# Performance work log

Hardware: AMD Instinct MI355X
Metric: run time of the kernel (lower is better)

The kernel has to match this reference:

```python
"""Hybrid chunk-causal streaming-encoder trunk, DEPTH consecutive residual layers.

Inputs : x (BATCH, SEQ, D_MODEL) float32 plus all learned parameters (per-layer stacks).
Output : (BATCH, SEQ, D_MODEL), the residual stream after DEPTH layers, with the meta tokens dropped.

The 16 learned meta tokens are prepended, so the working length is L = N_META + SEQ.
Even layers: pre-RMSNorm -> ONE combined input projection whose columns are split between
  [RG-LRU recurrent branch | RG-LRU GeLU gate | FoX q | FoX k | FoX v | FoX forget logits].
  The head-group outputs are concatenated and passed through ONE output projection. Then pre-RMSNorm -> SwiGLU.
Odd layers : pre-RMSNorm -> multi-scale retention (chunkwise-recurrent form, chunk-causal), then pre-RMSNorm -> SwiGLU.
"""
import jax, jax.numpy as jnp
from jax import lax

D_MODEL = 4096
BATCH = 4
SEQ = 4096
DEPTH = 2

CHUNK = 64
N_META = 16
Q_BLOCK = 128
RMS_EPS = 1e-6

LRU_WIDTH = D_MODEL // 2
LRU_BLOCKS = 16
LRU_BLOCK_DIM = LRU_WIDTH // LRU_BLOCKS
CONV_WIDTH = 4
LRU_C = 8.0
FOX_HEADS = 16
FOX_HEAD_DIM = (D_MODEL // 2) // FOX_HEADS
FOX_WIDTH = FOX_HEADS * FOX_HEAD_DIM
AB_IN = 2 * LRU_WIDTH + 3 * FOX_WIDTH + FOX_HEADS
AB_MIX = LRU_WIDTH + FOX_WIDTH

RET_HEADS = 16
RET_QK_DIM = D_MODEL // RET_HEADS
RET_V_DIM = 2 * D_MODEL // RET_HEADS
RET_QK_WIDTH = RET_HEADS * RET_QK_DIM
RET_V_WIDTH = RET_HEADS * RET_V_DIM
RET_IN = 2 * RET_QK_WIDTH + 2 * RET_V_WIDTH
ROPE_BASE = 10000.0

D_FF = -(-8 * D_MODEL // (3 * 256)) * 256

N_EVEN = (DEPTH + 1) // 2
N_ODD = DEPTH // 2


def rms_norm(x, g):
    xf = x.astype(jnp.float32)
    y = xf * lax.rsqrt(jnp.mean(xf * xf, axis=-1, keepdims=True) + RMS_EPS)
    return (y * g.astype(jnp.float32)).astype(x.dtype)


def swiglu(x, w_gate, w_up, w_down):
    return (jax.nn.silu(x @ w_gate) * (x @ w_up)) @ w_down


def causal_depthwise_conv(x, w, b):
    L = x.shape[1]
    K = w.shape[0]
    xp = jnp.pad(x, ((0, 0), (K - 1, 0), (0, 0)))
    y = b
    for j in range(K):
        y = y + xp[:, j:j + L] * w[j]
    return y


def rg_lru(x, w_a, b_a, w_x, b_x, lam):
    Bsz, L, C = x.shape
    xb = x.reshape(Bsz, L, LRU_BLOCKS, LRU_BLOCK_DIM)
    r = jax.nn.sigmoid(jnp.einsum('blnc,ncd->blnd', xb, w_a).reshape(Bsz, L, C) + b_a)
    i = jax.nn.sigmoid(jnp.einsum('blnc,ncd->blnd', xb, w_x).reshape(Bsz, L, C) + b_x)
    log_a = -LRU_C * jax.nn.softplus(-lam.astype(jnp.float32)) * r.astype(jnp.float32)
    a = jnp.exp(log_a)
    gated_x = jnp.sqrt(-jnp.expm1(2.0 * log_a)) * (i * x).astype(jnp.float32)

    def combine(p, q):
        a1, b1 = p
        a2, b2 = q
        return a1 * a2, a2 * b1 + b2

    _, h = lax.associative_scan(combine, (a, gated_x), axis=1)
    return h.astype(x.dtype)


def forgetting_attention(q, k, v, f_logit):
    Bsz, L, H, Dh = q.shape
    log_f = jax.nn.log_sigmoid(f_logit.astype(jnp.float32))
    cum = jnp.cumsum(log_f, axis=1).transpose(0, 2, 1)
    n_blocks = -(-L // Q_BLOCK)
    pad = n_blocks * Q_BLOCK - L
    qp = jnp.pad(q, ((0, 0), (0, pad), (0, 0), (0, 0)))
    cq = jnp.pad(cum, ((0, 0), (0, 0), (0, pad)))
    scale = Dh ** -0.5
    key_pos = jnp.arange(L)

    def block(i):
        start = i * Q_BLOCK
        qb = lax.dynamic_slice_in_dim(qp, start, Q_BLOCK, axis=1)
        cb = lax.dynamic_slice_in_dim(cq, start, Q_BLOCK, axis=2)
        s = jnp.einsum('bqhd,bkhd->bhqk', qb, k).astype(jnp.float32) * scale
        s = s + cb[..., None] - cum[:, :, None, :]
        qpos = start + jnp.arange(Q_BLOCK)
        s = jnp.where(key_pos[None, :] <= qpos[:, None], s, -jnp.inf)
        p = jax.nn.softmax(s, axis=-1).astype(v.dtype)
        return jnp.einsum('bhqk,bkhd->bqhd', p, v)

    out = lax.map(block, jnp.arange(n_blocks))
    out = out.transpose(1, 0, 2, 3, 4).reshape(Bsz, n_blocks * Q_BLOCK, H, Dh)
    return out[:, :L]


def lru_fox_mixer(h, w_in, b_f, conv_w, conv_b, w_a, b_a, w_x, b_x, lam, q_norm, k_norm, w_out):
    Bsz, L, _ = h.shape
    z = h @ w_in
    cuts = [LRU_WIDTH, 2 * LRU_WIDTH, 2 * LRU_WIDTH + FOX_WIDTH,
            2 * LRU_WIDTH + 2 * FOX_WIDTH, 2 * LRU_WIDTH + 3 * FOX_WIDTH]
    x_lru, gate, q, k, v, f = jnp.split(z, cuts, axis=-1)
    x_lru = causal_depthwise_conv(x_lru, conv_w, conv_b)
    y_lru = rg_lru(x_lru, w_a, b_a, w_x, b_x, lam) * jax.nn.gelu(gate)
    q = rms_norm(q.reshape(Bsz, L, FOX_HEADS, FOX_HEAD_DIM), q_norm)
    k = rms_norm(k.reshape(Bsz, L, FOX_HEADS, FOX_HEAD_DIM), k_norm)
    v = v.reshape(Bsz, L, FOX_HEADS, FOX_HEAD_DIM)
    y_fox = forgetting_attention(q, k, v, f + b_f).reshape(Bsz, L, FOX_WIDTH)
    return jnp.concatenate([y_lru, y_fox.astype(y_lru.dtype)], axis=-1) @ w_out


def rotary(x, pos):
    half = x.shape[-1] // 2
    inv = ROPE_BASE ** (-jnp.arange(half, dtype=jnp.float32) / half)
    ang = pos[:, None].astype(jnp.float32) * inv[None, :]
    cos = jnp.cos(ang)[None, :, None, :]
    sin = jnp.sin(ang)[None, :, None, :]
    xf = x.astype(jnp.float32)
    x1, x2 = xf[..., :half], xf[..., half:]
    return jnp.concatenate([x1 * cos - x2 * sin, x1 * sin + x2 * cos], axis=-1).astype(x.dtype)


def retention_mixer(h, w_in, ret_norm, w_out):
    Bsz, L, _ = h.shape
    z = h @ w_in
    q, k, v, g = jnp.split(z, [RET_QK_WIDTH, 2 * RET_QK_WIDTH, 2 * RET_QK_WIDTH + RET_V_WIDTH], axis=-1)
    pos = jnp.arange(L)
    q = rotary(q.reshape(Bsz, L, RET_HEADS, RET_QK_DIM), pos)
    k = rotary(k.reshape(Bsz, L, RET_HEADS, RET_QK_DIM), pos) * (RET_QK_DIM ** -0.5)
    v = v.reshape(Bsz, L, RET_HEADS, RET_V_DIM)
    lead = (-N_META) % CHUNK
    padw = ((0, 0), (lead, 0), (0, 0), (0, 0))
    Lp = L + lead
    n_chunks = Lp // CHUNK

    def to_chunks(t):
        return jnp.pad(t, padw).reshape(Bsz, n_chunks, CHUNK, RET_HEADS, -1).transpose(1, 0, 3, 2, 4)

    qc, kc, vc = to_chunks(q), to_chunks(k), to_chunks(v)
    log_gamma = jnp.log(1.0 - 2.0 ** (-5.0 - jnp.arange(RET_HEADS, dtype=jnp.float32)))
    idx = jnp.arange(CHUNK, dtype=jnp.float32)
    intra_decay = jnp.exp(log_gamma[:, None, None] * jnp.abs(idx[:, None] - idx[None, :]))
    q_decay = jnp.exp(log_gamma[:, None] * (idx + 1.0))[..., None]
    k_decay = jnp.exp(log_gamma[:, None] * (CHUNK - 1.0 - idx))[..., None]
    chunk_decay = jnp.exp(log_gamma * CHUNK)[:, None, None]

    def step(S, inp):
        qb, kb, vb = inp
        s = jnp.einsum('bhcd,bhmd->bhcm', qb, kb) * intra_decay
        o = jnp.einsum('bhcm,bhme->bhce', s, vb) + jnp.einsum('bhcd,bhde->bhce', qb * q_decay, S)
        S = S * chunk_decay + jnp.einsum('bhmd,bhme->bhde', kb * k_decay, vb)
        return S, o

    S0 = jnp.zeros((Bsz, RET_HEADS, RET_QK_DIM, RET_V_DIM), jnp.float32)
    _, o = lax.scan(step, S0, (qc, kc, vc))
    o = o.transpose(1, 0, 3, 2, 4).reshape(Bsz, Lp, RET_HEADS, RET_V_DIM)[:, lead:]
    o = rms_norm(o, ret_norm.reshape(RET_HEADS, RET_V_DIM)).reshape(Bsz, L, RET_V_WIDTH).astype(h.dtype)
    return (jax.nn.silu(g) * o) @ w_out


def setup_inputs(seed: int = 0) -> dict:
    key = jax.random.key(seed)
    ks = jax.random.split(key, 24)
    f32 = jnp.float32

    def nrm(k, shape, fan_in):
        return jax.random.normal(k, shape, f32) * (fan_in ** -0.5)

    def gain(k, shape):
        return 1.0 + 0.01 * jax.random.normal(k, shape, f32)

    def small(k, shape):
        return 0.01 * jax.random.normal(k, shape, f32)

    a0 = jax.random.uniform(ks[11], (N_EVEN, LRU_WIDTH), f32, 0.9, 0.999)
    p = a0 ** (1.0 / LRU_C)
    lam = jnp.log(p) - jnp.log1p(-p)
    return {
        "x": jax.random.normal(ks[0], (BATCH, SEQ, D_MODEL), f32),
        "meta_tokens": jax.random.normal(ks[1], (N_META, D_MODEL), f32),
        "ab_norm": gain(ks[2], (N_EVEN, D_MODEL)),
        "ab_w_in": nrm(ks[3], (N_EVEN, D_MODEL, AB_IN), D_MODEL),
        "ab_b_f": 2.0 + 0.1 * jax.random.normal(ks[4], (N_EVEN, FOX_HEADS), f32),
        "ab_conv_w": nrm(ks[5], (N_EVEN, CONV_WIDTH, LRU_WIDTH), CONV_WIDTH),
        "ab_conv_b": small(ks[6], (N_EVEN, LRU_WIDTH)),
        "ab_w_a": nrm(ks[7], (N_EVEN, LRU_BLOCKS, LRU_BLOCK_DIM, LRU_BLOCK_DIM), LRU_BLOCK_DIM),
        "ab_b_a": small(ks[8], (N_EVEN, LRU_WIDTH)),
        "ab_w_x": nrm(ks[9], (N_EVEN, LRU_BLOCKS, LRU_BLOCK_DIM, LRU_BLOCK_DIM), LRU_BLOCK_DIM),
        "ab_b_x": small(ks[10], (N_EVEN, LRU_WIDTH)),
        "ab_lambda": lam,
        "ab_q_norm": gain(ks[12], (N_EVEN, FOX_HEAD_DIM)),
        "ab_k_norm": gain(ks[13], (N_EVEN, FOX_HEAD_DIM)),
        "ab_w_out": nrm(ks[14], (N_EVEN, AB_MIX, D_MODEL), AB_MIX),
        "c_norm": gain(ks[15], (N_ODD, D_MODEL)),
        "c_w_in": nrm(ks[16], (N_ODD, D_MODEL, RET_IN), D_MODEL),
        "c_ret_norm": gain(ks[17], (N_ODD, RET_V_WIDTH)),
        "c_w_out": nrm(ks[18], (N_ODD, RET_V_WIDTH, D_MODEL), RET_V_WIDTH),
        "ffn_norm": gain(ks[19], (DEPTH, D_MODEL)),
        "ffn_w_gate": nrm(ks[20], (DEPTH, D_MODEL, D_FF), D_MODEL),
        "ffn_w_up": nrm(ks[21], (DEPTH, D_MODEL, D_FF), D_MODEL),
        "ffn_w_down": nrm(ks[22], (DEPTH, D_FF, D_MODEL), D_FF),
    }


def reference(x, meta_tokens, ab_norm, ab_w_in, ab_b_f, ab_conv_w, ab_conv_b, ab_w_a, ab_b_a,
              ab_w_x, ab_b_x, ab_lambda, ab_q_norm, ab_k_norm, ab_w_out, c_norm, c_w_in,
              c_ret_norm, c_w_out, ffn_norm, ffn_w_gate, ffn_w_up, ffn_w_down):
    Bsz = x.shape[0]
    meta = jnp.broadcast_to(meta_tokens[None].astype(x.dtype), (Bsz, N_META, D_MODEL))
    h = jnp.concatenate([meta, x], axis=1)
    for layer in range(DEPTH):
        j = layer // 2
        if layer % 2 == 0:
            h = h + lru_fox_mixer(rms_norm(h, ab_norm[j]), ab_w_in[j], ab_b_f[j], ab_conv_w[j],
                                  ab_conv_b[j], ab_w_a[j], ab_b_a[j], ab_w_x[j], ab_b_x[j],
                                  ab_lambda[j], ab_q_norm[j], ab_k_norm[j], ab_w_out[j])
        else:
            h = h + retention_mixer(rms_norm(h, c_norm[j]), c_w_in[j], c_ret_norm[j], c_w_out[j])
        h = h + swiglu(rms_norm(h, ffn_norm[layer]), ffn_w_gate[layer], ffn_w_up[layer], ffn_w_down[layer])
    return h[:, N_META:]
```

## Files before the change

kernel.hip:

```cpp
#include <hip/hip_runtime.h>
#include <cstdio>
#include <cstdint>
#ifndef MK_PER_PHASE
#define MK_PER_PHASE 0
#endif
constexpr int DM = 4096, NB = 4, SEQ = 4096, NMETA = 16, LSEQ = NMETA + SEQ;
constexpr int MTOK = NB * SEQ;
constexpr int MMETA = MTOK;
constexpr int MP = 65 * 256;
constexpr int LRU_W = 2048, FOX_H = 16, FOX_D = 128, AB_IN = 10256, AB_Z = 10240;
constexpr int RET_H = 16, RET_QK = 256, RET_V = 512, RET_IN = 24576, RET_VW = 8192;
constexpr int DFF = 11008;
constexpr float RMS_EPS = 1e-6f;
namespace pg8 {
#define PG8_LAS __attribute__((address_space(3)))
typedef unsigned short bf16_t;
typedef short bf16x8 __attribute__((ext_vector_type(8)));
typedef float f32x4 __attribute__((ext_vector_type(4)));
typedef unsigned u32x4 __attribute__((ext_vector_type(4)));
constexpr int BM = 256, BK = 64, HALF = 128, HTB = HALF * BK * 2  , STAGE_BYTES = 8 * HTB, NXCD = 8, WGM = 8;

__host__ __device__ __forceinline__ int lds_byte(int r, int c) { const int st = (r >> 4) * 2 + (c >> 5), rr = r & 15, cc = c & 31, ob = rr * 64 + cc * 2; return st * 1024 + (ob ^ (((ob >> 9) & 1) << 5)); }
__host__ __device__ __forceinline__ void stage_rc(int b, int& R, int& C) { const int st = b / 1024, sb = b % 1024, swz = sb ^ (((sb >> 9) & 1) << 5); R = (st >> 1) * 16 + swz / 64; C = (st & 1) * 32 + (swz % 64) / 2; }
__host__ __device__ __forceinline__ int perm32(int rho) { const int n = rho >> 4, i = rho & 15; return 8 * (i >> 2) + 4 * n + (i & 3); }

struct Unit { int pm, pn, kb, kn; };
struct Gemm { const bf16_t* A; const bf16_t* Bt; int M, N, K; };

struct StaticOrder {
    int nM, nN, nwg, G, c, ntk;
    __host__ __device__ void init(int M, int N, int K, int G_, int c_) { nM = M / BM; nN = N / BM; nwg = nM * nN; G = G_; c = c_; ntk = K / BK; }
    __host__ __device__ bool next(int i, Unit& u) const {
        const long L = (long)i * G + c; if (L >= nwg) return false;
        int wgid = (int)L; { const int q = nwg / NXCD, r = nwg % NXCD, xcd = wgid % NXCD, off = wgid / NXCD; wgid = (xcd < r ? xcd * (q + 1) : r * (q + 1) + (xcd - r) * q) + off; }
        const int nig = WGM * nN, gid = wgid / nig, fm = gid * WGM, gsz = (nM - fm) < WGM ? (nM - fm) : WGM;
        u.pm = fm + ((wgid % nig) % gsz); u.pn = (wgid % nig) / gsz; u.kb = 0; u.kn = ntk; return true;
    }
    __device__ __forceinline__ void a_ready(const Unit&) const {}
    __device__ __forceinline__ void done(const Unit&) const {}
};

struct SplitMetaOrder : StaticOrder {
    int nreg, nsplit; unsigned* ticket; volatile PG8_LAS unsigned* flag;
    __device__ void init2(int N, int K, int G_, int c_, unsigned* ticket_, volatile PG8_LAS unsigned* flag_) { init(64 * BM, N, K, G_, c_); nreg = nwg; nsplit = 16; ticket = ticket_; flag = flag_; }
    __device__ bool next(int i, Unit& u) const {
        const long L = (long)i * G + c;
        if (L < nreg) return StaticOrder::next(i, u);
        const int x = (int)(L - nreg); if (x >= nsplit * nN) return false;
        const int s = x % nsplit; u.pm = 64; u.pn = x / nsplit;
        const int base = (ntk / 2) / nsplit, rem = (ntk / 2) % nsplit;
        u.kb = 2 * (s * base + (s < rem ? s : rem)); u.kn = 2 * (base + (s < rem ? 1 : 0)); return true;
    }
    __device__ __forceinline__ void a_ready(const Unit&) const {}
    __device__ __forceinline__ void done(const Unit& u) const {
        if (u.pm == 64) { asm volatile("s_waitcnt vmcnt(0)" ::: "memory");
            if ((threadIdx.x & 63) == 0) { const unsigned old = __hip_atomic_fetch_add(ticket, 1u, __ATOMIC_RELAXED, __HIP_MEMORY_SCOPE_AGENT); if (old + 1u == (unsigned)(nsplit * nN * 8)) flag[0] = 1u; } }
    }
};
__device__ __forceinline__ unsigned cvt_pk_bf16(float lo, float hi) { unsigned r; asm volatile("v_cvt_pk_bf16_f32 %0, %1, %2" : "=v"(r) : "v"(lo), "v"(hi)); return r; }
__device__ __forceinline__ u32x4 pack8(const f32x4 a, const f32x4 b) { u32x4 w; w.x = cvt_pk_bf16(a[0], a[1]); w.y = cvt_pk_bf16(a[2], a[3]); w.z = cvt_pk_bf16(b[0], b[1]); w.w = cvt_pk_bf16(b[2], b[3]); return w; }
__device__ __forceinline__ float row_rstd(const float* ssq, int r) { return 1.0f / sqrtf(ssq[r] * (1.0f / 4096.0f) + RMS_EPS); }

struct EpiIn0 {
    static constexpr bool PERM = true, AFTER_DRAIN = false;
    bf16_t* Z; float* F; const float* ssq;
    __device__ __forceinline__ void operator()(const f32x4 (&acc)[2][2][4][2], const Unit& u, int wr, int wc, int fr, int fq) const {
        const int row0 = u.pm * BM + wr * 64 + fr;
        if (u.pn < 40) {
            const int col0 = u.pn * BM + wc * 32 + 8 * fq;
#pragma unroll
            for (int ai = 0; ai < 2; ++ai)
#pragma unroll
                for (int m = 0; m < 4; ++m) { const int r = row0 + ai * HALF + m * 16; const float rs = row_rstd(ssq, r); bf16_t* rowp = Z + (size_t)r * AB_Z + col0;
#pragma unroll
                    for (int bj = 0; bj < 2; ++bj) *(u32x4*)(rowp + bj * HALF) = pack8(acc[ai][bj][m][0] * rs, acc[ai][bj][m][1] * rs); }
        } else if (wc == 0 && fq < 2) {
#pragma unroll
            for (int ai = 0; ai < 2; ++ai)
#pragma unroll
                for (int m = 0; m < 4; ++m) { const int r = row0 + ai * HALF + m * 16; const float rs = row_rstd(ssq, r); float* fp = F + (size_t)r * 16 + 8 * fq;
                    *(f32x4*)(fp) = acc[ai][0][m][0] * rs; *(f32x4*)(fp + 4) = acc[ai][0][m][1] * rs; }
        }
    }
};
struct EpiRes {
    static constexpr bool PERM = true, AFTER_DRAIN = false;
    float* Htok; float* Hmeta; bf16_t* XB; float* ssq_out; int K_TILES;
    __device__ __forceinline__ void operator()(const f32x4 (&acc)[2][2][4][2], const Unit& u, int wr, int wc, int fr, int fq) const {
        const int row0 = u.pm * BM + wr * 64 + fr, col0 = u.pn * BM + wc * 32 + 8 * fq;
        if (u.pm == MTOK / BM && u.kn != K_TILES) {
            if (wr == 0) {
#pragma unroll
                for (int m = 0; m < 4; ++m) { float* hp = Hmeta + (size_t)(m * 16 + fr) * DM + col0;
#pragma unroll
                    for (int bj = 0; bj < 2; ++bj)
#pragma unroll
                        for (int n = 0; n < 2; ++n)
#pragma unroll
                            for (int j = 0; j < 4; ++j) atomicAdd(hp + bj * HALF + 4 * n + j, acc[0][bj][m][n][j]); } }
            return; }
        float* H = u.pm < MTOK / BM ? Htok : Hmeta - (size_t)MTOK * DM;
#pragma unroll
        for (int ai = 0; ai < 2; ++ai)
#pragma unroll
            for (int m = 0; m < 4; ++m) { const int r = row0 + ai * HALF + m * 16; float* hp = H + (size_t)r * DM + col0; bf16_t* xp = XB + (size_t)r * DM + col0; float s = 0.f;
#pragma unroll
                for (int bj = 0; bj < 2; ++bj) { const f32x4 v0 = *(const f32x4*)(hp + bj * HALF) + acc[ai][bj][m][0], v1 = *(const f32x4*)(hp + bj * HALF + 4) + acc[ai][bj][m][1];
                    *(f32x4*)(hp + bj * HALF) = v0; *(f32x4*)(hp + bj * HALF + 4) = v1; *(u32x4*)(xp + bj * HALF) = pack8(v0, v1);
                    s += (v0[0] * v0[0] + v0[1] * v0[1]) + (v0[2] * v0[2] + v0[3] * v0[3]) + (v1[0] * v1[0] + v1[1] * v1[1]) + (v1[2] * v1[2] + v1[3] * v1[3]); }
                s += __shfl_xor(s, 16); s += __shfl_xor(s, 32);
                if (fq == 0) atomicAdd(ssq_out + r, s);
                asm volatile("" ::: "memory"); }
    }
};
struct EpiFinal {
    static constexpr bool PERM = true, AFTER_DRAIN = false;
    float* OUT;
    __device__ __forceinline__ void operator()(const f32x4 (&acc)[2][2][4][2], const Unit& u, int wr, int wc, int fr, int fq) const {
        const int row0 = u.pm * BM + wr * 64 + fr, col0 = u.pn * BM + wc * 32 + 8 * fq;
#pragma unroll
        for (int ai = 0; ai < 2; ++ai)
#pragma unroll
            for (int m = 0; m < 4; ++m) { const int r = row0 + ai * HALF + m * 16; float* op = OUT + (size_t)r * DM + col0; const float* hp = op;
#pragma unroll
                for (int bj = 0; bj < 2; ++bj) { const f32x4 v0 = *(const f32x4*)(hp + bj * HALF) + acc[ai][bj][m][0], v1 = *(const f32x4*)(hp + bj * HALF + 4) + acc[ai][bj][m][1];
                    *(f32x4*)(op + bj * HALF) = v0; *(f32x4*)(op + bj * HALF + 4) = v1; }
                asm volatile("" ::: "memory"); }
    }
};
struct EpiGU {
    static constexpr bool PERM = true, AFTER_DRAIN = false;
    bf16_t* HID; const float* ssq;
    __device__ __forceinline__ void operator()(const f32x4 (&acc)[2][2][4][2], const Unit& u, int wr, int wc, int fr, int fq) const {
        const int row0 = u.pm * BM + wr * 64 + fr, col0 = u.pn * HALF + wc * 32 + 8 * fq;
#pragma unroll
        for (int ai = 0; ai < 2; ++ai)
#pragma unroll
            for (int m = 0; m < 4; ++m) { const int r = row0 + ai * HALF + m * 16; const float rs = row_rstd(ssq, r); f32x4 o[2];
#pragma unroll
                for (int n = 0; n < 2; ++n)
#pragma unroll
                    for (int j = 0; j < 4; ++j) { const float g = acc[ai][0][m][n][j] * rs, uu = acc[ai][1][m][n][j] * rs;
                        o[n][j] = g * uu * __builtin_amdgcn_rcpf(1.0f + __expf(-g)); }
                *(u32x4*)(HID + (size_t)r * DFF + col0) = pack8(o[0], o[1]); }
    }
};
struct EpiIn1 {
    static constexpr bool PERM = true, AFTER_DRAIN = false;
    bf16_t* Z; const float* ssq;
    __device__ __forceinline__ void operator()(const f32x4 (&acc)[2][2][4][2], const Unit& u, int wr, int wc, int fr, int fq) const {
        const int row0 = u.pm * BM + wr * 64 + fr, col0 = u.pn * BM + wc * 32 + 8 * fq;
        if (u.pn < 32) {
            const float sc = u.pn < 16 ? 1.0f : 0.0625f;
            float inv[2][4];
#pragma unroll
            for (int n = 0; n < 2; ++n)
#pragma unroll
                for (int j = 0; j < 4; ++j) inv[n][j] = exp2f(-(float)(wc * 32 + 8 * fq + 4 * n + j) * (13.287712379549449f / 128.0f));
#pragma unroll
            for (int ai = 0; ai < 2; ++ai)
#pragma unroll
                for (int m = 0; m < 4; ++m) { const int r = row0 + ai * HALF + m * 16; const float rs = row_rstd(ssq, r) * sc;
                    const float t = (float)(r < MTOK ? NMETA + (r & (SEQ - 1)) : ((r - MTOK) & 15));
                    f32x4 o1[2], o2[2];
#pragma unroll
                    for (int n = 0; n < 2; ++n)
#pragma unroll
                        for (int j = 0; j < 4; ++j) { const float x1 = acc[ai][0][m][n][j] * rs, x2 = acc[ai][1][m][n][j] * rs;
                            const float ang = t * inv[n][j]; float rev = ang * 0.15915494309189535f; rev = rev - floorf(rev);
                            const float c = __builtin_amdgcn_cosf(rev), s = __builtin_amdgcn_sinf(rev);
                            o1[n][j] = x1 * c - x2 * s; o2[n][j] = x1 * s + x2 * c; }
                    bf16_t* rowp = Z + (size_t)r * RET_IN + col0;
                    *(u32x4*)(rowp) = pack8(o1[0], o1[1]); *(u32x4*)(rowp + HALF) = pack8(o2[0], o2[1]); }
        } else {
#pragma unroll
            for (int ai = 0; ai < 2; ++ai)
#pragma unroll
                for (int m = 0; m < 4; ++m) { const int r = row0 + ai * HALF + m * 16; const float rs = row_rstd(ssq, r); bf16_t* rowp = Z + (size_t)r * RET_IN + col0;
#pragma unroll
                    for (int bj = 0; bj < 2; ++bj) *(u32x4*)(rowp + bj * HALF) = pack8(acc[ai][bj][m][0] * rs, acc[ai][bj][m][1] * rs); }
        }
    }
};

template <class Epi, class Sched, bool ALIGN_EPI = false, bool SP2 = false>
__device__ __forceinline__ void gemm_phase(PG8_LAS unsigned char* lds, const Gemm g, const Sched& S, const Epi& E) {
    const int tid = threadIdx.x, wid = __builtin_amdgcn_readfirstlane(tid >> 6), lane = tid & 63, wr = wid >> 2, wc = wid & 3, fr = lane & 15, fq = lane >> 4;
    const int K = g.K; int nt;
    unsigned voffA[2], voffB[2];
#pragma unroll
    for (int i = 0; i < 2; ++i) { int R, C; stage_rc(tid * 16 + i * 8192, R, C); const int Rb = Epi::PERM ? ((R & ~31) + perm32(R & 31)) : R;
        voffA[i] = (unsigned)(R * K + C) * 2u; voffB[i] = (unsigned)(Rb * K + C) * 2u; }
    const size_t kstep = (size_t)(BK * 2);
    const size_t hstep = (size_t)HALF * K * 2;
    const size_t tstep = 2 * hstep;
    const unsigned ldsw = (unsigned)wid * 1024u;
    const int aoff = lds_byte(wr * 64 + fr, fq * 8), boff = lds_byte(wc * 32 + fr, fq * 8);
#define PG8_SA(b, h) (((b) * 2 + (h)) * HTB)
#define PG8_SB(b, h) ((4 + (b) * 2 + (h)) * HTB)
#define PG8_STAGE(bufoff, gbase, voff) do { _Pragma("unroll") for (int _i = 0; _i < 2; ++_i) \
        __builtin_amdgcn_global_load_lds((const unsigned*)((const char*)(gbase) + (voff)[_i]), (PG8_LAS unsigned*)(lds + (bufoff) + ldsw + _i * 8192), 16, 0, 0); } while (0)
#define PG8_LDA(dst, b, h) do { _Pragma("unroll") for (int m = 0; m < 4; ++m) _Pragma("unroll") for (int k = 0; k < 2; ++k) dst[m][k] = *(const PG8_LAS bf16x8*)(lds + PG8_SA(b, h) + aoff + m * 2048 + k * 1024); } while (0)
#define PG8_LDB(dst, b, h) do { _Pragma("unroll") for (int n = 0; n < 2; ++n) _Pragma("unroll") for (int k = 0; k < 2; ++k) dst[n][k] = *(const PG8_LAS bf16x8*)(lds + PG8_SB(b, h) + boff + n * 2048 + k * 1024); } while (0)
#define PG8_MMA(ai, bj, At, Bt) do { __builtin_amdgcn_s_setprio(1); _Pragma("unroll") for (int m = 0; m < 4; ++m) _Pragma("unroll") for (int n = 0; n < 2; ++n) _Pragma("unroll") for (int k = 0; k < 2; ++k) \
        acc[ai][bj][m][n] = __builtin_amdgcn_mfma_f32_16x16x32_bf16(Bt[n][k], At[m][k], acc[ai][bj][m][n], 0, 0, 0); __builtin_amdgcn_s_setprio(0); } while (0)
#define PG8_WAIT_V(n) asm volatile("s_waitcnt vmcnt(" #n ")" ::: "memory")
#define PG8_WAIT_L(n) asm volatile("s_waitcnt lgkmcnt(" #n ")" ::: "memory")
#define PG8_BAR __builtin_amdgcn_s_barrier()
#define PG8_SCHED __builtin_amdgcn_sched_barrier(0)
    Unit cur, nxt; int ui = 0;
    if (!S.next(0, cur)) return;
    nt = cur.kn;
    f32x4 acc[2][2][4][2];
#pragma unroll
    for (int a = 0; a < 2; ++a)
#pragma unroll
        for (int b = 0; b < 2; ++b)
#pragma unroll
            for (int m = 0; m < 4; ++m)
#pragma unroll
                for (int n = 0; n < 2; ++n) acc[a][b][m][n] = (f32x4){0.f, 0.f, 0.f, 0.f};
    bf16x8 At[4][2], B0[2][2], B1[2][2];
    const char* cA = (const char*)g.A + (size_t)cur.pm * tstep + (size_t)cur.kb * kstep; const char* cB = (const char*)g.Bt + (size_t)cur.pn * tstep + (size_t)cur.kb * kstep;
    S.a_ready(cur);
    if constexpr (SP2) {
        PG8_STAGE(PG8_SB(0, 0), cB, voffB); PG8_STAGE(PG8_SB(0, 1), cB + hstep, voffB); PG8_STAGE(PG8_SA(0, 0), cA, voffA); PG8_STAGE(PG8_SA(0, 1), cA + hstep, voffA);
        if (wr == 1) PG8_BAR;
        PG8_WAIT_V(2); PG8_BAR;
        PG8_STAGE(PG8_SB(1, 0), cB + kstep, voffB); PG8_STAGE(PG8_SA(1, 0), cA + kstep, voffA); PG8_STAGE(PG8_SB(1, 1), cB + hstep + kstep, voffB);
        PG8_WAIT_V(6); PG8_BAR;
    } else {
        PG8_STAGE(PG8_SB(0, 0), cB, voffB); PG8_STAGE(PG8_SA(0, 0), cA, voffA); PG8_STAGE(PG8_SB(0, 1), cB + hstep, voffB); PG8_STAGE(PG8_SA(0, 1), cA + hstep, voffA);
        if (wr == 1) PG8_BAR;
        PG8_WAIT_V(4); PG8_BAR;
        PG8_STAGE(PG8_SB(1, 0), cB + kstep, voffB); PG8_STAGE(PG8_SA(1, 0), cA + kstep, voffA); PG8_STAGE(PG8_SB(1, 1), cB + hstep + kstep, voffB);
        PG8_WAIT_V(6); PG8_BAR;
    }
    for (;;) {
        const bool has_next = S.next(ui + 1, nxt);
        const char* nA = has_next ? (const char*)g.A + (size_t)nxt.pm * tstep + (size_t)nxt.kb * kstep : cA; const char* nB = has_next ? (const char*)g.Bt + (size_t)nxt.pn * tstep + (size_t)nxt.kb * kstep : cB;
        for (int t = 0; t < nt; t += 2) {
            const bool last = (t == nt - 2);
            const char* a1 = cA + (size_t)(t + 1) * kstep;
            const char* a2 = last ? nA : cA + (size_t)(t + 2) * kstep; const char* b2 = last ? nB : cB + (size_t)(t + 2) * kstep;
            const char* a3 = a2 + kstep; const char* b3 = b2 + kstep;
            if (last && has_next) S.a_ready(nxt);
            if constexpr (SP2) {
            PG8_LDB(B0, 0, 0); PG8_LDB(B1, 0, 1); PG8_SCHED; PG8_LDA(At, 0, 0); PG8_STAGE(PG8_SA(1, 1), a1 + hstep, voffA);
            PG8_WAIT_V(8); PG8_WAIT_L(0); PG8_BAR; PG8_MMA(0, 0, At, B0); PG8_MMA(0, 1, At, B1); PG8_BAR; PG8_SCHED;
            PG8_LDA(At, 0, 1); PG8_STAGE(PG8_SB(0, 0), b2, voffB); PG8_STAGE(PG8_SB(0, 1), b2 + hstep, voffB); PG8_STAGE(PG8_SA(0, 0), a2, voffA);
            PG8_WAIT_V(8); PG8_WAIT_L(0); PG8_BAR; PG8_MMA(1, 0, At, B0); PG8_MMA(1, 1, At, B1); PG8_BAR; PG8_SCHED;
            PG8_LDB(B0, 1, 0); PG8_LDB(B1, 1, 1); PG8_SCHED; PG8_LDA(At, 1, 0); PG8_STAGE(PG8_SA(0, 1), a2 + hstep, voffA);
            PG8_WAIT_V(8); PG8_WAIT_L(0); PG8_BAR; PG8_MMA(0, 0, At, B0); PG8_MMA(0, 1, At, B1); PG8_BAR; PG8_SCHED;
            PG8_LDA(At, 1, 1); PG8_STAGE(PG8_SB(1, 0), b3, voffB); PG8_STAGE(PG8_SB(1, 1), b3 + hstep, voffB); PG8_STAGE(PG8_SA(1, 0), a3, voffA);
            PG8_WAIT_V(8); PG8_WAIT_L(0); PG8_BAR; PG8_MMA(1, 0, At, B0); PG8_MMA(1, 1, At, B1); PG8_BAR; PG8_SCHED;
            } else {
            PG8_LDB(B0, 0, 0); PG8_SCHED; PG8_LDA(At, 0, 0); PG8_STAGE(PG8_SA(1, 1), a1 + hstep, voffA);
            PG8_WAIT_L(8); PG8_BAR; PG8_WAIT_L(0); PG8_MMA(0, 0, At, B0); PG8_BAR; PG8_SCHED;
            PG8_LDB(B1, 0, 1); PG8_STAGE(PG8_SB(0, 0), b2, voffB);
            PG8_BAR; PG8_WAIT_L(0); PG8_MMA(0, 1, At, B1); PG8_BAR;
            PG8_LDA(At, 0, 1); PG8_STAGE(PG8_SA(0, 0), a2, voffA);
            PG8_BAR; PG8_WAIT_L(0); PG8_MMA(1, 0, At, B0); PG8_BAR; PG8_SCHED;
            PG8_STAGE(PG8_SB(0, 1), b2 + hstep, voffB);
            PG8_WAIT_V(6); PG8_BAR; PG8_MMA(1, 1, At, B1); PG8_BAR;
            PG8_LDB(B0, 1, 0); PG8_SCHED; PG8_LDA(At, 1, 0); PG8_STAGE(PG8_SA(0, 1), a2 + hstep, voffA);
            PG8_WAIT_L(8); PG8_BAR; PG8_WAIT_L(0); PG8_MMA(0, 0, At, B0); PG8_BAR; PG8_SCHED;
            PG8_LDB(B1, 1, 1); PG8_STAGE(PG8_SB(1, 0), b3, voffB);
            PG8_BAR; PG8_WAIT_L(0); PG8_MMA(0, 1, At, B1); PG8_BAR;
            PG8_LDA(At, 1, 1); PG8_STAGE(PG8_SA(1, 0), a3, voffA);
            PG8_BAR; PG8_WAIT_L(0); PG8_MMA(1, 0, At, B0); PG8_BAR; PG8_SCHED;
            PG8_STAGE(PG8_SB(1, 1), b3 + hstep, voffB);
            PG8_WAIT_V(6); PG8_BAR; PG8_MMA(1, 1, At, B1); PG8_BAR;
            }
        }
        if constexpr (ALIGN_EPI) { if (wr == 0) PG8_BAR; }
        if constexpr (!Epi::AFTER_DRAIN) { E(acc, cur, wr, wc, fr, fq); S.done(cur); }
        if (!has_next) break;
#pragma unroll
        for (int a = 0; a < 2; ++a)
#pragma unroll
            for (int b = 0; b < 2; ++b)
#pragma unroll
                for (int m = 0; m < 4; ++m)
#pragma unroll
                    for (int n = 0; n < 2; ++n) acc[a][b][m][n] = (f32x4){0.f, 0.f, 0.f, 0.f};
        cur = nxt; cA = nA; cB = nB; ++ui; nt = cur.kn;
        if constexpr (ALIGN_EPI) { if (wr == 1) PG8_BAR; }
    }
    PG8_WAIT_V(0);
    if constexpr (!ALIGN_EPI) { if (wr == 0) PG8_BAR; }
    PG8_BAR;
    if constexpr (Epi::AFTER_DRAIN) { E.fused(acc, cur, wr, wc, fr, fq, lds, wid, lane); S.done(cur); }
#undef PG8_SA
#undef PG8_SB
#undef PG8_STAGE
#undef PG8_LDA
#undef PG8_LDB
#undef PG8_MMA
#undef PG8_WAIT_V
#undef PG8_WAIT_L
#undef PG8_BAR
#undef PG8_SCHED
}
}

constexpr size_t MiB = 1u << 20;
constexpr size_t WS_CTL = 0, CTL_ZERO_BYTES = 2 * MiB;
constexpr size_t WS_SSQ1 = 64 * 1024, WS_SSQ2 = 192 * 1024, WS_SSQ3 = 320 * 1024, WS_SSQO = 512 * 1024;
constexpr size_t WS_SSQ0 = 2 * MiB;
constexpr size_t WS_FBUF = 2 * MiB + 512 * 1024;
constexpr size_t WS_HMETA = 4 * MiB;
constexpr size_t WS_WIN0 = 8 * MiB, WS_WOUT0 = 90 * MiB, WS_WGU0 = 122 * MiB, WS_WD0 = 294 * MiB, WS_WIN1 = 380 * MiB, WS_WOUT1 = 572 * MiB, WS_WGU1 = 636 * MiB, WS_WD1 = 808 * MiB;
constexpr size_t WS_WAT = 894 * MiB, WS_WXT = WS_WAT + 512 * 1024;
constexpr size_t WS_XB = 896 * MiB, WS_Z = 1026 * MiB, WS_END = 1806 * MiB;
constexpr size_t WS_Y0 = WS_Z + 400 * MiB;
constexpr size_t WS_Y1 = 8 * MiB;
static_assert(WS_SSQO + (size_t)MP * 16 * 4 <= CTL_ZERO_BYTES && WS_FBUF + (size_t)MP * 16 * 4 <= WS_HMETA && WS_HMETA + (size_t)256 * DM * 4 <= WS_WIN0, "ctl map");
static_assert(WS_WIN0 + (size_t)41 * 256 * DM * 2 <= WS_WOUT0 && WS_WGU0 + (size_t)2 * DFF * DM * 2 <= WS_WD0 && WS_WD0 + (size_t)DM * DFF * 2 <= WS_WIN1 && WS_WIN1 + (size_t)RET_IN * DM * 2 <= WS_WOUT1, "weight map");
static_assert(WS_WOUT1 + (size_t)DM * RET_VW * 2 <= WS_WGU1 && WS_WGU1 + (size_t)2 * DFF * DM * 2 <= WS_WD1 && WS_WD1 + (size_t)DM * DFF * 2 <= WS_WAT, "weight map 2");
static_assert(WS_XB + (size_t)MP * DM * 2 <= WS_Z && WS_Z + (size_t)MP * RET_IN * 2 <= WS_END && WS_Z + (size_t)MP * AB_Z * 2 <= WS_Y0 && WS_Z + (size_t)MP * DFF * 2 <= WS_Y0 && WS_Y0 + (size_t)MP * DM * 2 <= WS_END && WS_Y1 + (size_t)MP * RET_VW * 2 <= WS_WD0, "activation map");
constexpr int CW_TMO = 0, CW_Q2 = 64, CW_TK3 = 256, CW_TK5 = 320, CW_BAR = 4096;
constexpr int RING_BYTES = 131072;
constexpr int LDS_BYTES = 147456;
constexpr int MISC_OFF = LDS_BYTES - 256;
constexpr int NWAVES = 8, NTHREADS = 512;
constexpr int NPHASES = 12;

#define GAS __attribute__((address_space(1)))
#define LAS __attribute__((address_space(3)))
typedef unsigned short bf16;
typedef unsigned v4u __attribute__((ext_vector_type(4)));
typedef unsigned v2u __attribute__((ext_vector_type(2)));
typedef float f32x4 __attribute__((ext_vector_type(4)));
typedef short bf16x8 __attribute__((ext_vector_type(8)));
typedef short bf16x4 __attribute__((ext_vector_type(4)));
typedef GAS unsigned gu32;
#define RLX_AGENT __ATOMIC_RELAXED, __HIP_MEMORY_SCOPE_AGENT
#define LDS_WAIT() asm volatile("s_waitcnt lgkmcnt(0)" ::: "memory")
#define VM_WAIT() asm volatile("s_waitcnt vmcnt(0)" ::: "memory")
__device__ __forceinline__ unsigned f2bf(float f) { unsigned u = __builtin_bit_cast(unsigned, f); return (u + 0x7fffu + ((u >> 16) & 1u)) >> 16; }
__device__ __forceinline__ unsigned pk2(float lo, float hi) { return pg8::cvt_pk_bf16(lo, hi); }
__device__ __forceinline__ float bflo(unsigned w) { return __builtin_bit_cast(float, w << 16); }
__device__ __forceinline__ float bfhi(unsigned w) { return __builtin_bit_cast(float, w & 0xffff0000u); }
__device__ __forceinline__ float bf2f(unsigned short h) { return __builtin_bit_cast(float, (unsigned)h << 16); }
__device__ __forceinline__ void unpack8(const v4u w, float (&f)[8]) { f[0] = bflo(w.x); f[1] = bfhi(w.x); f[2] = bflo(w.y); f[3] = bfhi(w.y); f[4] = bflo(w.z); f[5] = bfhi(w.z); f[6] = bflo(w.w); f[7] = bfhi(w.w); }
__device__ __forceinline__ v4u pack8f(const float (&f)[8]) { v4u w; w.x = pk2(f[0], f[1]); w.y = pk2(f[2], f[3]); w.z = pk2(f[4], f[5]); w.w = pk2(f[6], f[7]); return w; }
__device__ __forceinline__ int row_of(int b, int t) { return t < NMETA ? MMETA + NMETA * b + t : b * SEQ + (t - NMETA); }
__device__ __forceinline__ f32x4 mfma16(bf16x8 a, bf16x8 b, f32x4 c) { return __builtin_amdgcn_mfma_f32_16x16x32_bf16(a, b, c, 0, 0, 0); }

#define XB_TMO      128
#define XB_XCNT(j)  (256  + 64 * (j))
#define XB_XSUB(j)  (1280 + 64 * (j))
#define XB_XGEN(j)  (2304 + 64 * (j))
#define XB_TOP      3328
#define XB_TOPGEN   3392
#define XCD_BAR_WORDS 3456
#define XB_SPIN_CAP (1u << 22)

__device__ __forceinline__ unsigned xb_ld(unsigned* p)              { return __hip_atomic_load(p, __ATOMIC_RELAXED, __HIP_MEMORY_SCOPE_AGENT); }
__device__ __forceinline__ unsigned xb_add(unsigned* p, unsigned v) { return __hip_atomic_fetch_add(p, v, __ATOMIC_RELAXED, __HIP_MEMORY_SCOPE_AGENT); }
__device__ __forceinline__ unsigned xb_xcc_id() { return (unsigned)__builtin_amdgcn_s_getreg((3 << 11) | 20) & 0xFu; }
#define XB_SPIN(cond, bar) do { unsigned _sp = 0; while (cond) { __builtin_amdgcn_s_sleep(1); \
    if ((++_sp & 255u) == 0u) { if (xb_ld(&(bar)[XB_TMO])) break; if (_sp > XB_SPIN_CAP) { atomicAdd(&(bar)[XB_TMO], 1u); break; } } } } while (0)

struct XcdBarrier {
    unsigned* bar; unsigned x;
    volatile LAS unsigned* st;
};
__device__ __forceinline__ XcdBarrier xcd_barrier_post(unsigned* bar, volatile LAS unsigned* st) {
    XcdBarrier b; b.bar = bar; b.x = xb_xcc_id(); b.st = st;
    if (threadIdx.x == 0) (void)xb_add(&bar[XB_XCNT(b.x)], 1u);
    return b;
}
__device__ __forceinline__ void xcd_barrier_complete(unsigned* bar, unsigned x, unsigned& nloc, unsigned& nx) {
    const unsigned G = gridDim.x * gridDim.y * gridDim.z;
    unsigned sum, cnt, mine, sp = 0u;
    for (;;) {
        sum = 0u; cnt = 0u; mine = 0u;
#pragma unroll
        for (unsigned j = 0; j < 16; ++j) { const unsigned c = xb_ld(&bar[XB_XCNT(j)]); sum += c; cnt += (c > 0u) ? 1u : 0u; mine = (j == x) ? c : mine; }
        if (sum == G) break;
        __builtin_amdgcn_s_sleep(1);
        if ((++sp & 255u) == 0u) { if (xb_ld(&bar[XB_TMO])) break; if (sp > XB_SPIN_CAP) { atomicAdd(&bar[XB_TMO], 1u); break; } }
    }
    nloc = mine > 0u ? mine : 1u; nx = cnt > 0u ? cnt : 1u;
}
__device__ __forceinline__ void xcd_barrier(const XcdBarrier& b) {
    asm volatile("s_waitcnt vmcnt(0)" ::: "memory");
    __syncthreads();
    if (threadIdx.x == 0) {
        unsigned* bar = b.bar;
        __builtin_amdgcn_s_waitcnt(0);
        unsigned nloc = b.st[0], nx = b.st[1];
        if (nloc == 0u) { xcd_barrier_complete(bar, b.x, nloc, nx); b.st[0] = nloc; b.st[1] = nx; }
        const unsigned old = xb_add(&bar[XB_XSUB(b.x)], 1u);
        const unsigned gen = old / nloc;
        if (old + 1u == (gen + 1u) * nloc) {
            __builtin_amdgcn_fence(__ATOMIC_RELEASE, "agent");
            asm volatile("s_waitcnt vmcnt(0)" ::: "memory");
            const unsigned og = xb_add(&bar[XB_TOP], 1u);
            const unsigned tg = og / nx;
            if (og + 1u == (tg + 1u) * nx) xb_add(&bar[XB_TOPGEN], 1u);
            else XB_SPIN(xb_ld(&bar[XB_TOPGEN]) == tg, bar);
            __builtin_amdgcn_fence(__ATOMIC_ACQUIRE, "agent");
            xb_add(&bar[XB_XGEN(b.x)], 1u);
            asm volatile("s_waitcnt vmcnt(0)" ::: "memory");
        } else {
            XB_SPIN(xb_ld(&bar[XB_XGEN(b.x)]) == gen, bar);
            __builtin_amdgcn_fence(__ATOMIC_ACQUIRE, "agent");
            asm volatile("s_waitcnt vmcnt(0)" ::: "memory");
        }
    }
    __syncthreads();
}

struct Args { const float* in[23]; float* out; unsigned char* ws; int ph_lo, ph_hi; };
__device__ __forceinline__ float* h_row(float* out, unsigned char* ws, int r) { return r < MTOK ? out + (size_t)r * DM : (float*)(ws + WS_HMETA) + (size_t)(r - MTOK) * DM; }
struct Frame {
    LAS unsigned char* lds;
    volatile LAS unsigned* MISC;
    unsigned char* ws;
    int tid, lane, wave, G;
};
__device__ __forceinline__ float wave_sum(float v) {
#pragma unroll
    for (int o = 1; o < 64; o <<= 1) v += __shfl_xor(v, o);
    return v;
}

template <int MODE, int KC>
__device__ __forceinline__ void p0_tr(const float* W, int K, int N, const float* gain, bf16* WT, int item, int lane) {
    const int nnb = (N + 255) / 256, kc = item / nnb, nb = item - kc * nnb, k0 = kc * KC;
    const int n = nb * 256 + 4 * lane; const bool ok = n < N;
    const int d0 = MODE == 0 ? n : (MODE == 1 ? 256 * (n >> 7) + (n & 127) : 256 * (n >> 7) + 128 + (n & 127));
    const float* src = W + (size_t)k0 * N + (ok ? n : 0); bf16* dst = WT + (size_t)d0 * K + k0;
    f32x4 va[8], vb[8];
#define P0_LOAD(v, k8) do { _Pragma("unroll") for (int j = 0; j < 8; ++j) v[j] = *(const GAS f32x4*)(src + (size_t)((k8) * 8 + j) * N); } while (0)
#define P0_STORE(v, k8) do { if (gain) { _Pragma("unroll") for (int j = 0; j < 8; ++j) v[j] *= gain[k0 + (k8) * 8 + j]; } \
        if (ok) { _Pragma("unroll") for (int c = 0; c < 4; ++c) { v4u o; o.x = pk2(v[0][c], v[1][c]); o.y = pk2(v[2][c], v[3][c]); o.z = pk2(v[4][c], v[5][c]); o.w = pk2(v[6][c], v[7][c]); \
            *(GAS v4u*)(dst + (size_t)c * K + (k8) * 8) = o; } } } while (0)
    P0_LOAD(va, 0);
    for (int k8 = 0; k8 < KC / 8; k8 += 2) {
        P0_LOAD(vb, k8 + 1);
        P0_STORE(va, k8);
        if (k8 + 2 < KC / 8) P0_LOAD(va, k8 + 2);
        P0_STORE(vb, k8 + 1);
    }
#undef P0_LOAD
#undef P0_STORE
}
__device__ __forceinline__ void p0_row(Frame& F, const float* x, const float* meta, float* out, int r) {
    float* hrow = h_row(out, F.ws, r); bf16* xrow = (bf16*)(F.ws + WS_XB) + (size_t)r * DM;
    const float* src = r < MTOK ? x + (size_t)r * DM : meta + (size_t)((r - MTOK) & 15) * DM;
    const bool pad = r >= MTOK + NB * NMETA;
    float s = 0.f;
#pragma unroll 4
    for (int j = 0; j < 16; ++j) { const int e = (F.lane + 64 * j) * 4;
        f32x4 v = pad ? (f32x4){0.f, 0.f, 0.f, 0.f} : *(const GAS f32x4*)(src + e);
        s += (v.x * v.x + v.y * v.y) + (v.z * v.z + v.w * v.w);
        *(GAS f32x4*)(hrow + e) = v; v2u w; w.x = pk2(v.x, v.y); w.y = pk2(v.z, v.w); *(GAS v2u*)(xrow + e) = w; }
    s = wave_sum(s);
    if (F.lane == 0) ((float*)(F.ws + WS_SSQ0))[r] = s;
}
__device__ __forceinline__ void p0_prologue(Frame& F, const Args& A) {
    const int gw = __builtin_amdgcn_readfirstlane(blockIdx.x * NWAVES + F.wave), NGW = F.G * NWAVES;
    unsigned char* ws = F.ws;
    constexpr int KC = 128;
    constexpr int I_IN0 = 41 * (DM / KC), I_SQ = 16 * (DM / KC), I_G = 43 * (DM / KC), I_D = 16 * (DFF / KC), I_IN1 = 96 * (DM / KC), I_O1 = 16 * (RET_VW / KC), I_BD = 16 * 1;
    constexpr int NITEMS = I_IN0 + I_SQ + 2 * (2 * I_G + I_D) + I_IN1 + I_O1 + 2 * I_BD;
    for (int it = gw; it < NITEMS; it += NGW) {
        int r = it;
        if (r < I_IN0) { p0_tr<0, KC>(A.in[3], DM, AB_IN, A.in[2], (bf16*)(ws + WS_WIN0), r, F.lane); continue; } r -= I_IN0;
        if (r < I_SQ) { p0_tr<0, KC>(A.in[14], DM, DM, nullptr, (bf16*)(ws + WS_WOUT0), r, F.lane); continue; } r -= I_SQ;
        if (r < I_G) { p0_tr<1, KC>(A.in[20], DM, DFF, A.in[19], (bf16*)(ws + WS_WGU0), r, F.lane); continue; } r -= I_G;
        if (r < I_G) { p0_tr<2, KC>(A.in[21], DM, DFF, A.in[19], (bf16*)(ws + WS_WGU0), r, F.lane); continue; } r -= I_G;
        if (r < I_D) { p0_tr<0, KC>(A.in[22], DFF, DM, nullptr, (bf16*)(ws + WS_WD0), r, F.lane); continue; } r -= I_D;
        if (r < I_IN1) { p0_tr<0, KC>(A.in[16], DM, RET_IN, A.in[15], (bf16*)(ws + WS_WIN1), r, F.lane); continue; } r -= I_IN1;
        if (r < I_O1) { p0_tr<0, KC>(A.in[18], RET_VW, DM, nullptr, (bf16*)(ws + WS_WOUT1), r, F.lane); continue; } r -= I_O1;
        if (r < I_G) { p0_tr<1, KC>(A.in[20] + (size_t)DM * DFF, DM, DFF, A.in[19] + DM, (bf16*)(ws + WS_WGU1), r, F.lane); continue; } r -= I_G;
        if (r < I_G) { p0_tr<2, KC>(A.in[21] + (size_t)DM * DFF, DM, DFF, A.in[19] + DM, (bf16*)(ws + WS_WGU1), r, F.lane); continue; } r -= I_G;
        if (r < I_D) { p0_tr<0, KC>(A.in[22] + (size_t)DFF * DM, DFF, DM, nullptr, (bf16*)(ws + WS_WD1), r, F.lane); continue; } r -= I_D;
        if (r < I_BD) { const int blk = r; p0_tr<0, KC>(A.in[7] + (size_t)blk * 16384, 128, 128, nullptr, (bf16*)(ws + WS_WAT) + (size_t)blk * 16384, 0, F.lane); continue; } r -= I_BD;
        { const int blk = r; p0_tr<0, KC>(A.in[9] + (size_t)blk * 16384, 128, 128, nullptr, (bf16*)(ws + WS_WXT) + (size_t)blk * 16384, 0, F.lane); }
    }
    for (int m = gw; m < MP; m += NGW) p0_row(F, A.in[0], A.in[1], A.out, m);
}

__device__ __forceinline__ float sigmoidf_fast(float x) { return __builtin_amdgcn_rcpf(1.0f + __expf(-x)); }
__device__ __forceinline__ float gelu_tanh(float g) { const float z = 0.7978845608028654f * (g + 0.044715f * g * g * g); const float e = __expf(2.0f * z); return 0.5f * g * (2.0f - 2.0f * __builtin_amdgcn_rcpf(e + 1.0f)); }

constexpr int LRU_XA = 0, LRU_XA_STRIDE = 272, LRU_XF = 17408, LRU_XF_STRIDE = 132  , LRU_SA = 51200, LRU_SB = 83968, LRU_CARRY = 116736;
__device__ __forceinline__ void lru_item(Frame& F, const Args& A, int b, int n) {
    const bf16* z0 = (const bf16*)(F.ws + WS_Z); bf16* y0 = (bf16*)(F.ws + WS_Y0);
    const int tid = F.tid, lane = F.lane, w = F.wave, fr = lane & 15, fq = lane >> 4;
    LAS unsigned char* lds = F.lds;
    LAS float* XF = (LAS float*)(lds + LRU_XF); LAS float* SA = (LAS float*)(lds + LRU_SA); LAS float* SB = (LAS float*)(lds + LRU_SB); LAS float* CARRY = (LAS float*)(lds + LRU_CARRY);
    const int c8 = (tid & 15) * 8, r4 = tid >> 4;
    const int ch0 = n * 128 + c8;
    float cw[4][8], cb[8];
#pragma unroll
    for (int e = 0; e < 8; ++e) { cb[e] = A.in[6][ch0 + e];
#pragma unroll
        for (int j = 0; j < 4; ++j) cw[j][e] = A.in[5][j * LRU_W + ch0 + e]; }
    const int dch = n * 128 + 16 * w + fr;
    const float ba = A.in[8][dch], bx = A.in[10][dch];
    const float cneg = -8.0f * log1pf(expf(-A.in[11][dch]));
    bf16x8 bwa[4], bwx[4];
    { const bf16* wat = (const bf16*)(F.ws + WS_WAT) + ((size_t)n * 128 + 16 * w + fr) * 128 + 8 * fq; const bf16* wxt = (const bf16*)(F.ws + WS_WXT) + ((size_t)n * 128 + 16 * w + fr) * 128 + 8 * fq;
#pragma unroll
      for (int ks = 0; ks < 4; ++ks) { bwa[ks] = *(const bf16x8*)(wat + 32 * ks); bwx[ks] = *(const bf16x8*)(wxt + 32 * ks); } }
    if (tid < 128) CARRY[tid] = 0.f;
    for (int tau = 0; tau < 65; ++tau) {
        v4u gv[2];
#pragma unroll
        for (int q = 0; q < 2; ++q) {
            const int rr = r4 + 32 * q, t = 64 * tau + rr - 48;
            float xc[8];
#pragma unroll
            for (int e = 0; e < 8; ++e) xc[e] = cb[e];
            gv[q] = (v4u){0u, 0u, 0u, 0u};
            if (t >= 0) {
                gv[q] = *(const GAS v4u*)(z0 + (size_t)row_of(b, t) * AB_Z + LRU_W + ch0);
#pragma unroll
                for (int j = 0; j < 4; ++j) { const int tj = t - 3 + j;
                    if (tj >= 0) { const v4u xv = *(const GAS v4u*)(z0 + (size_t)row_of(b, tj) * AB_Z + ch0); float xf[8]; unpack8(xv, xf);
#pragma unroll
                        for (int e = 0; e < 8; ++e) xc[e] += cw[j][e] * xf[e]; } }
            }
            *(LAS v4u*)(lds + LRU_XA + rr * LRU_XA_STRIDE + c8 * 2) = pack8f(xc);
            *(LAS f32x4*)(XF + rr * LRU_XF_STRIDE + c8) = (f32x4){xc[0], xc[1], xc[2], xc[3]};
            *(LAS f32x4*)(XF + rr * LRU_XF_STRIDE + c8 + 4) = (f32x4){xc[4], xc[5], xc[6], xc[7]};
        }
        __syncthreads();
        f32x4 accr[4], acci[4];
#pragma unroll
        for (int m = 0; m < 4; ++m) { accr[m] = (f32x4){0.f, 0.f, 0.f, 0.f}; acci[m] = (f32x4){0.f, 0.f, 0.f, 0.f}; }
#pragma unroll
        for (int m = 0; m < 4; ++m)
#pragma unroll
            for (int ks = 0; ks < 4; ++ks) { const bf16x8 a = *(const LAS bf16x8*)(lds + LRU_XA + (16 * m + fr) * LRU_XA_STRIDE + (32 * ks + 8 * fq) * 2);
                accr[m] = mfma16(a, bwa[ks], accr[m]); acci[m] = mfma16(a, bwx[ks], acci[m]); }
#pragma unroll
        for (int m = 0; m < 4; ++m)
#pragma unroll
            for (int g = 0; g < 4; ++g) { const int rr = 16 * m + 4 * fq + g, d = 16 * w + fr;
                const float rg = sigmoidf_fast(accr[m][g] + ba), ig = sigmoidf_fast(acci[m][g] + bx);
                const float la = cneg * rg; const float av = __expf(la); const float mult = sqrtf(fmaxf(1.0f - __expf(2.0f * la), 0.f));
                float bv = mult * (ig * XF[rr * LRU_XF_STRIDE + d]);
                if (tau == 0 && rr < 48) bv = 0.f;
                SA[rr * 128 + d] = av; SB[rr * 128 + d] = bv; }
        __syncthreads();
        if (tid < 128) { float h = CARRY[tid];
#pragma unroll 8
            for (int rr = 0; rr < 64; ++rr) { h = SA[rr * 128 + tid] * h + SB[rr * 128 + tid]; SB[rr * 128 + tid] = h; }
            CARRY[tid] = h; }
        __syncthreads();
#pragma unroll
        for (int q = 0; q < 2; ++q) {
            const int rr = r4 + 32 * q, t = 64 * tau + rr - 48;
            if (t >= 0) { float gf[8], o[8]; unpack8(gv[q], gf);
                const f32x4 h0 = *(const LAS f32x4*)(SB + rr * 128 + c8), h1 = *(const LAS f32x4*)(SB + rr * 128 + c8 + 4);
#pragma unroll
                for (int e = 0; e < 4; ++e) { o[e] = h0[e] * gelu_tanh(gf[e]); o[e + 4] = h1[e] * gelu_tanh(gf[e + 4]); }
                *(GAS v4u*)(y0 + (size_t)row_of(b, t) * DM + ch0) = pack8f(o); }
        }
    }
    __syncthreads();
}

constexpr int AT_KT = 0, AT_KT_STRIDE = 272, AT_VT = 17408, AT_VT_STRIDE = 144, AT_PS = 35840, AT_PS_STRIDE = 144, AT_CUM = 72704, AT_SCAN = 90112;
__device__ __forceinline__ float log_sigmoid(float x) { return fminf(x, 0.f) - log1pf(__expf(-fabsf(x))); }
__device__ __forceinline__ void attn_item(Frame& F, const Args& A, int b, int h, int j) {
    const bf16* z0 = (const bf16*)(F.ws + WS_Z); bf16* y0 = (bf16*)(F.ws + WS_Y0); const float* fbuf = (const float*)(F.ws + WS_FBUF);
    const int tid = F.tid, lane = F.lane, w = F.wave, fr = lane & 15, fq = lane >> 4;
    LAS unsigned char* lds = F.lds;
    LAS float* CUM = (LAS float*)(lds + AT_CUM); LAS float* SCAN = (LAS float*)(lds + AT_SCAN);
    LAS unsigned char* PSw = lds + AT_PS + w * (32 * AT_PS_STRIDE);
    constexpr float LOG2E = 1.4426950408889634f;
    const int nT = NMETA + 256 * j;
    { const float bf_h = A.in[4][h];
      float loc[9]; float run = 0.f;
#pragma unroll
      for (int e = 0; e < 9; ++e) { const int t = 9 * tid + e; float v = 0.f; if (t < nT) v = log_sigmoid(fbuf[(size_t)row_of(b, t) * 16 + h] + bf_h); run += v; loc[e] = run; }
      float inc = run;
#pragma unroll
      for (int o = 1; o < 64; o <<= 1) { const float t = __shfl_up(inc, o); if (lane >= o) inc += t; }
      if (lane == 63) SCAN[w] = inc;
      __syncthreads();
      float off = inc - run;
      for (int k = 0; k < w; ++k) off += SCAN[k];
#pragma unroll
      for (int e = 0; e < 9; ++e) { const int t = 9 * tid + e; if (t < nT) CUM[t + 240] = (off + loc[e]) * LOG2E; }
      if (tid < 240) CUM[tid] = 0.f;
      __syncthreads(); }
    bf16x8 qf[2][4]; float bq[2][4];
    const int ubase = 256 * j + 32 * w;
#pragma unroll
    for (int m = 0; m < 2; ++m) {
        const int u = ubase + 16 * m + fr; const int t = u - 240; const int r = row_of(b, t < 0 ? 0 : t);
        const bf16* qp = z0 + (size_t)r * AB_Z + 4096 + 128 * h + 8 * fq;
        float qv[4][8]; float s = 0.f;
#pragma unroll
        for (int ks = 0; ks < 4; ++ks) { const v4u raw = *(const GAS v4u*)(qp + 32 * ks); unpack8(raw, qv[ks]);
#pragma unroll
            for (int e = 0; e < 8; ++e) s += qv[ks][e] * qv[ks][e]; }
        s += __shfl_xor(s, 16); s += __shfl_xor(s, 32);
        const float rs = (1.0f / sqrtf(s * (1.0f / 128.0f) + RMS_EPS)) * (0.08838834764831845f * LOG2E);
#pragma unroll
        for (int ks = 0; ks < 4; ++ks) { float o[8];
#pragma unroll
            for (int e = 0; e < 8; ++e) o[e] = qv[ks][e] * rs * A.in[12][32 * ks + 8 * fq + e];
            const v4u pk = pack8f(o); qf[m][ks] = __builtin_bit_cast(bf16x8, pk); }
#pragma unroll
        for (int g = 0; g < 4; ++g) bq[m][g] = CUM[ubase + 16 * m + 4 * fq + g];
    }
    f32x4 O[2][8]; float mrow[2][4], lrow[2][4];
#pragma unroll
    for (int m = 0; m < 2; ++m) {
#pragma unroll
        for (int dt = 0; dt < 8; ++dt) O[m][dt] = (f32x4){0.f, 0.f, 0.f, 0.f};
#pragma unroll
        for (int g = 0; g < 4; ++g) { mrow[m][g] = -1e30f; lrow[m][g] = 0.f; } }
    const int imax = 4 * j + 3;
    const int skey = tid >> 3, sdc = (tid & 7) * 16;
    v4u kreg[2], vreg[2];
    { const int t = 64 * 3 + skey - 240; const int r = row_of(b, t < 0 ? 0 : t); const bf16* kp = z0 + (size_t)r * AB_Z + 6144 + 128 * h + sdc; const bf16* vp = z0 + (size_t)r * AB_Z + 8192 + 128 * h + sdc;
      kreg[0] = *(const GAS v4u*)(kp); kreg[1] = *(const GAS v4u*)(kp + 8); vreg[0] = *(const GAS v4u*)(vp); vreg[1] = *(const GAS v4u*)(vp + 8); }
    for (int i = 3; i <= imax; ++i) {
        __syncthreads();
        { float kv[16]; { float a8[8], b8[8]; unpack8(kreg[0], a8); unpack8(kreg[1], b8);
#pragma unroll
            for (int e = 0; e < 8; ++e) { kv[e] = a8[e]; kv[8 + e] = b8[e]; } }
          float s = 0.f;
#pragma unroll
          for (int e = 0; e < 16; ++e) s += kv[e] * kv[e];
          s += __shfl_xor(s, 1); s += __shfl_xor(s, 2); s += __shfl_xor(s, 4);
          const float rs = 1.0f / sqrtf(s * (1.0f / 128.0f) + RMS_EPS);
          float o0[8], o1[8];
          { const f32x4 g0 = *(const GAS f32x4*)(A.in[13] + sdc), g1 = *(const GAS f32x4*)(A.in[13] + sdc + 4), g2 = *(const GAS f32x4*)(A.in[13] + sdc + 8), g3 = *(const GAS f32x4*)(A.in[13] + sdc + 12);
#pragma unroll
          for (int e = 0; e < 4; ++e) { o0[e] = kv[e] * rs * g0[e]; o0[4 + e] = kv[4 + e] * rs * g1[e]; o1[e] = kv[8 + e] * rs * g2[e]; o1[4 + e] = kv[12 + e] * rs * g3[e]; } }
          *(LAS v4u*)(lds + AT_KT + skey * AT_KT_STRIDE + sdc * 2) = pack8f(o0);
          *(LAS v4u*)(lds + AT_KT + skey * AT_KT_STRIDE + sdc * 2 + 16) = pack8f(o1);
          const unsigned vw[8] = {vreg[0].x, vreg[0].y, vreg[0].z, vreg[0].w, vreg[1].x, vreg[1].y, vreg[1].z, vreg[1].w};
#pragma unroll
          for (int e = 0; e < 8; ++e) { *(LAS unsigned short*)(lds + AT_VT + (sdc + 2 * e) * AT_VT_STRIDE + skey * 2) = (unsigned short)(vw[e] & 0xffffu);
              *(LAS unsigned short*)(lds + AT_VT + (sdc + 2 * e + 1) * AT_VT_STRIDE + skey * 2) = (unsigned short)(vw[e] >> 16); } }
        __syncthreads();
        if (i < imax) { const int t = 64 * (i + 1) + skey - 240; const int r = row_of(b, t); const bf16* kp = z0 + (size_t)r * AB_Z + 6144 + 128 * h + sdc; const bf16* vp = z0 + (size_t)r * AB_Z + 8192 + 128 * h + sdc;
            kreg[0] = *(const GAS v4u*)(kp); kreg[1] = *(const GAS v4u*)(kp + 8); vreg[0] = *(const GAS v4u*)(vp); vreg[1] = *(const GAS v4u*)(vp + 8); }
        if (64 * i <= ubase + 31) {
            f32x4 S[2][4];
#pragma unroll
            for (int m = 0; m < 2; ++m)
#pragma unroll
                for (int nt = 0; nt < 4; ++nt) S[m][nt] = (f32x4){0.f, 0.f, 0.f, 0.f};
#pragma unroll
            for (int nt = 0; nt < 4; ++nt)
#pragma unroll
                for (int ks = 0; ks < 4; ++ks) { const bf16x8 kf = *(const LAS bf16x8*)(lds + AT_KT + (16 * nt + fr) * AT_KT_STRIDE + (32 * ks + 8 * fq) * 2);
                    S[0][nt] = mfma16(qf[0][ks], kf, S[0][nt]); S[1][nt] = mfma16(qf[1][ks], kf, S[1][nt]); }
            float bk[4];
#pragma unroll
            for (int nt = 0; nt < 4; ++nt) bk[nt] = CUM[64 * i + 16 * nt + fr];
            const bool need_mask = (i == 3) || (64 * i + 63 > ubase);
            float alpha[2][4];
#pragma unroll
            for (int m = 0; m < 2; ++m)
#pragma unroll
                for (int g = 0; g < 4; ++g) {
                    const int uq = ubase + 16 * m + 4 * fq + g;
                    float mx = -__builtin_inff();
#pragma unroll
                    for (int nt = 0; nt < 4; ++nt) { float sv = S[m][nt][g] + (bq[m][g] - bk[nt]);
                        if (need_mask) { const int uk = 64 * i + 16 * nt + fr; if (uk > uq || uk < 240) sv = -__builtin_inff(); }
                        S[m][nt][g] = sv; mx = fmaxf(mx, sv); }
                    mx = fmaxf(mx, __shfl_xor(mx, 1)); mx = fmaxf(mx, __shfl_xor(mx, 2)); mx = fmaxf(mx, __shfl_xor(mx, 4)); mx = fmaxf(mx, __shfl_xor(mx, 8));
                    const float mn = fmaxf(mrow[m][g], mx);
                    alpha[m][g] = __builtin_amdgcn_exp2f(mrow[m][g] - mn); mrow[m][g] = mn;
                    float ps = 0.f;
#pragma unroll
                    for (int nt = 0; nt < 4; ++nt) { const float p = __builtin_amdgcn_exp2f(S[m][nt][g] - mn); ps += p;
                        *(LAS unsigned short*)(PSw + (16 * m + 4 * fq + g) * AT_PS_STRIDE + (16 * nt + fr) * 2) = (unsigned short)(pk2(p, 0.f) & 0xffffu); }
                    lrow[m][g] = lrow[m][g] * alpha[m][g] + ps;
                }
#pragma unroll
            for (int m = 0; m < 2; ++m)
#pragma unroll
                for (int dt = 0; dt < 8; ++dt)
#pragma unroll
                    for (int g = 0; g < 4; ++g) O[m][dt][g] *= alpha[m][g];
            LDS_WAIT();
            bf16x8 pf[2][2];
#pragma unroll
            for (int m = 0; m < 2; ++m)
#pragma unroll
                for (int k2 = 0; k2 < 2; ++k2) pf[m][k2] = *(const LAS bf16x8*)(PSw + (16 * m + fr) * AT_PS_STRIDE + (32 * k2 + 8 * fq) * 2);
#pragma unroll
            for (int dt = 0; dt < 8; ++dt)
#pragma unroll
                for (int k2 = 0; k2 < 2; ++k2) { const bf16x8 vf = *(const LAS bf16x8*)(lds + AT_VT + (16 * dt + fr) * AT_VT_STRIDE + (32 * k2 + 8 * fq) * 2);
                    O[0][dt] = mfma16(pf[0][k2], vf, O[0][dt]); O[1][dt] = mfma16(pf[1][k2], vf, O[1][dt]); }
        }
    }
#pragma unroll
    for (int m = 0; m < 2; ++m)
#pragma unroll
        for (int g = 0; g < 4; ++g) {
            float l = lrow[m][g]; l += __shfl_xor(l, 1); l += __shfl_xor(l, 2); l += __shfl_xor(l, 4); l += __shfl_xor(l, 8);
            const int t = ubase + 16 * m + 4 * fq + g - 240;
            if (t >= 0) { const float il = 1.0f / l; bf16* op = y0 + (size_t)row_of(b, t) * DM + LRU_W + 128 * h + fr;
#pragma unroll
                for (int dt = 0; dt < 8; ++dt) op[16 * dt] = (bf16)(pk2(O[m][dt][g] * il, 0.f) & 0xffffu); }
        }
    __syncthreads();
}

__device__ __forceinline__ int p2_fetch(Frame& F, gu32* qctr) {
    if (F.tid == 0) F.MISC[0] = __hip_atomic_fetch_add(qctr, 1u, RLX_AGENT);
    __syncthreads();
    const int item = (int)F.MISC[0];
    __syncthreads();
    return item;
}
__device__ __forceinline__ void p2_mixer0(Frame& F, const Args& A, int rep) {
    gu32* qctr = (gu32*)(F.ws + WS_CTL) + CW_Q2 + 64 * rep;
    constexpr int N_LRU = NB * 16, N_ATT = NB * FOX_H * 17;
    int item = p2_fetch(F, qctr);
    while (item < N_LRU) { lru_item(F, A, item >> 4, item & 15); item = p2_fetch(F, qctr); }
    while (item < N_LRU + N_ATT) { const int a = item - N_LRU; const int j = 16 - a / 64, bh = a % 64; attn_item(F, A, bh >> 4, bh & 15, j); item = p2_fetch(F, qctr); }
}

constexpr int RT_QS = 0, RT_QS_STRIDE = 528, RT_KN = 33792, RT_KT = 67584, RT_T_STRIDE = 144, RT_VT = 104448, RT_SS = 122880;
static_assert(RT_SS + 64 * RT_T_STRIDE <= MISC_OFF, "retention LDS map");
__device__ __forceinline__ int ret_row(int b, int c, int idx) { return c == 0 ? (idx < 48 ? -1 : MMETA + NMETA * b + (idx - 48)) : b * SEQ + 64 * (c - 1) + idx; }
__device__ __forceinline__ void ret_item(Frame& F, const Args& A, int b, int h, int es, bool accum) {
    const bf16* z1 = (const bf16*)(F.ws + WS_Z); bf16* ob = (bf16*)(F.ws + WS_Y1); float* ssqo = (float*)(F.ws + WS_SSQO);
    const int tid = F.tid, lane = F.lane, w = F.wave, fr = lane & 15, fq = lane >> 4;
    LAS unsigned char* lds = F.lds;
    const float lg = log1pf(-exp2f(-5.0f - (float)h)) * 1.4426950408889634f;
    const float cdec = exp2f(lg * 64.0f);
    f32x4 Sacc[16];
#pragma unroll
    for (int dt = 0; dt < 16; ++dt) Sacc[dt] = (f32x4){0.f, 0.f, 0.f, 0.f};
    const int qrow = tid >> 5, qd = (tid & 31) * 8;
    const int vrow = tid >> 4, ve = (tid & 15) * 8;
    v4u qreg[4], kreg[4], vreg[2];
    const size_t qcol = (size_t)h * RET_QK + qd, kcol = 4096 + (size_t)h * RET_QK + qd, vcol = 8192 + (size_t)h * RET_V + 128 * es + ve;
#define RT_PREFETCH(c) do { \
        _Pragma("unroll") for (int k = 0; k < 4; ++k) { const int r = ret_row(b, (c), qrow + 16 * k); \
            if (r >= 0) { qreg[k] = *(const GAS v4u*)(z1 + (size_t)r * RET_IN + qcol); kreg[k] = *(const GAS v4u*)(z1 + (size_t)r * RET_IN + kcol); } \
            else { qreg[k] = (v4u){0u, 0u, 0u, 0u}; kreg[k] = (v4u){0u, 0u, 0u, 0u}; } } \
        _Pragma("unroll") for (int k = 0; k < 2; ++k) { const int r = ret_row(b, (c), vrow + 32 * k); \
            if (r >= 0) vreg[k] = *(const GAS v4u*)(z1 + (size_t)r * RET_IN + vcol); else vreg[k] = (v4u){0u, 0u, 0u, 0u}; } } while (0)
    RT_PREFETCH(0);
    for (int c = 0; c < 65; ++c) {
        __syncthreads();
#pragma unroll
        for (int k = 0; k < 4; ++k) { const int m = qrow + 16 * k;
            *(LAS v4u*)(lds + RT_QS + m * RT_QS_STRIDE + qd * 2) = qreg[k];
            *(LAS v4u*)(lds + RT_KN + m * RT_QS_STRIDE + qd * 2) = kreg[k];
            float kf[8]; unpack8(kreg[k], kf); const float kd = exp2f(lg * (float)(63 - m));
#pragma unroll
            for (int e = 0; e < 8; e += 2) { const unsigned pk = pk2(kf[e] * kd, kf[e + 1] * kd);
                *(LAS unsigned short*)(lds + RT_KT + (qd + e) * RT_T_STRIDE + m * 2) = (unsigned short)(pk & 0xffffu);
                *(LAS unsigned short*)(lds + RT_KT + (qd + e + 1) * RT_T_STRIDE + m * 2) = (unsigned short)(pk >> 16); } }
#pragma unroll
        for (int k = 0; k < 2; ++k) { const int m = vrow + 32 * k; const unsigned vw[4] = {vreg[k].x, vreg[k].y, vreg[k].z, vreg[k].w};
#pragma unroll
            for (int e = 0; e < 4; ++e) { *(LAS unsigned short*)(lds + RT_VT + (ve + 2 * e) * RT_T_STRIDE + m * 2) = (unsigned short)(vw[e] & 0xffffu);
                *(LAS unsigned short*)(lds + RT_VT + (ve + 2 * e + 1) * RT_T_STRIDE + m * 2) = (unsigned short)(vw[e] >> 16); } }
        __syncthreads();
        if (c < 64) RT_PREFETCH(c + 1);
        { const int it = w >> 1, mt0 = 2 * (w & 1);
          f32x4 sacc[2] = {(f32x4){0.f, 0.f, 0.f, 0.f}, (f32x4){0.f, 0.f, 0.f, 0.f}};
#pragma unroll
          for (int ks = 0; ks < 8; ++ks) { const bf16x8 a = *(const LAS bf16x8*)(lds + RT_QS + (16 * it + fr) * RT_QS_STRIDE + (32 * ks + 8 * fq) * 2);
#pragma unroll
              for (int q = 0; q < 2; ++q) { const bf16x8 kb = *(const LAS bf16x8*)(lds + RT_KN + (16 * (mt0 + q) + fr) * RT_QS_STRIDE + (32 * ks + 8 * fq) * 2); sacc[q] = mfma16(a, kb, sacc[q]); } }
#pragma unroll
          for (int q = 0; q < 2; ++q)
#pragma unroll
              for (int g = 0; g < 4; ++g) { const int i = 16 * it + 4 * fq + g, m = 16 * (mt0 + q) + fr; const int dd = i > m ? i - m : m - i;
                  const float sv = sacc[q][g] * exp2f(lg * (float)dd);
                  *(LAS unsigned short*)(lds + RT_SS + i * RT_T_STRIDE + m * 2) = (unsigned short)(pk2(sv, 0.f) & 0xffffu); } }
        __syncthreads();
        f32x4 acc[4];
#pragma unroll
        for (int mi = 0; mi < 4; ++mi) acc[mi] = (f32x4){0.f, 0.f, 0.f, 0.f};
#pragma unroll
        for (int kk = 0; kk < 8; ++kk) {
            v4u bw; bw.x = pk2(Sacc[2 * kk][0], Sacc[2 * kk][1]); bw.y = pk2(Sacc[2 * kk][2], Sacc[2 * kk][3]); bw.z = pk2(Sacc[2 * kk + 1][0], Sacc[2 * kk + 1][1]); bw.w = pk2(Sacc[2 * kk + 1][2], Sacc[2 * kk + 1][3]);
            const bf16x8 bfrag = __builtin_bit_cast(bf16x8, bw);
#pragma unroll
            for (int mi = 0; mi < 4; ++mi) { const LAS unsigned char* qp = lds + RT_QS + (16 * mi + fr) * RT_QS_STRIDE + (32 * kk + 4 * fq) * 2;
                const v2u lo = *(const LAS v2u*)(qp), hi = *(const LAS v2u*)(qp + 32);
                v4u aw; aw.x = lo.x; aw.y = lo.y; aw.z = hi.x; aw.w = hi.y;
                acc[mi] = mfma16(__builtin_bit_cast(bf16x8, aw), bfrag, acc[mi]); } }
#pragma unroll
        for (int mi = 0; mi < 4; ++mi)
#pragma unroll
            for (int g = 0; g < 4; ++g) acc[mi][g] *= exp2f(lg * (float)(16 * mi + 4 * fq + g + 1));
        bf16x8 vf[2];
#pragma unroll
        for (int k2 = 0; k2 < 2; ++k2) vf[k2] = *(const LAS bf16x8*)(lds + RT_VT + (16 * w + fr) * RT_T_STRIDE + (32 * k2 + 8 * fq) * 2);
#pragma unroll
        for (int mi = 0; mi < 4; ++mi)
#pragma unroll
            for (int k2 = 0; k2 < 2; ++k2) { const bf16x8 a = *(const LAS bf16x8*)(lds + RT_SS + (16 * mi + fr) * RT_T_STRIDE + (32 * k2 + 8 * fq) * 2); acc[mi] = mfma16(a, vf[k2], acc[mi]); }
        if (c > 0) {
#pragma unroll
            for (int mi = 0; mi < 4; ++mi)
#pragma unroll
                for (int g = 0; g < 4; ++g) { const int r = b * SEQ + 64 * (c - 1) + 16 * mi + 4 * fq + g; const float v = acc[mi][g];
                    ob[(size_t)r * RET_VW + h * RET_V + 128 * es + 16 * w + fr] = (bf16)(pk2(v, 0.f) & 0xffffu);
                    float sq = v * v; sq += __shfl_xor(sq, 1); sq += __shfl_xor(sq, 2); sq += __shfl_xor(sq, 4); sq += __shfl_xor(sq, 8);
                    if (fr == 0 && accum) atomicAdd(ssqo + (size_t)r * 16 + h, sq); }
        }
#pragma unroll
        for (int dt = 0; dt < 16; ++dt) { Sacc[dt] *= cdec;
#pragma unroll
            for (int k2 = 0; k2 < 2; ++k2) { const bf16x8 a = *(const LAS bf16x8*)(lds + RT_KT + (16 * dt + fr) * RT_T_STRIDE + (32 * k2 + 8 * fq) * 2); Sacc[dt] = mfma16(a, vf[k2], Sacc[dt]); } }
    }
#undef RT_PREFETCH
    __syncthreads();
}
__device__ __forceinline__ void p7_retention(Frame& F, const Args& A, bool accum) {
    for (int item = blockIdx.x; item < NB * RET_H * 4; item += F.G) ret_item(F, A, item >> 6, (item >> 2) & 15, item & 3, accum);
}
__device__ __forceinline__ void p8_gate(Frame& F, const Args& A) {
    const bf16* z1 = (const bf16*)(F.ws + WS_Z); bf16* ob = (bf16*)(F.ws + WS_Y1); const float* ssqo = (const float*)(F.ws + WS_SSQO); const float* gain = A.in[17];
    const size_t total = (size_t)MTOK * (RET_VW / 8), stride = (size_t)F.G * NTHREADS;
    for (size_t idx = (size_t)blockIdx.x * NTHREADS + F.tid; idx < total; idx += stride) {
        const int r = (int)(idx >> 10), c = (int)(idx & 1023) * 8, hd = c >> 9;
        const v4u gw = *(const GAS v4u*)(z1 + (size_t)r * RET_IN + 16384 + c); const v4u ow = *(const GAS v4u*)(ob + (size_t)r * RET_VW + c);
        const f32x4 g0 = *(const GAS f32x4*)(gain + c), g1 = *(const GAS f32x4*)(gain + c + 4);
        const float rs = 1.0f / sqrtf(ssqo[(size_t)r * 16 + hd] * (1.0f / 512.0f) + RMS_EPS);
        float gf[8], of[8], y[8]; unpack8(gw, gf); unpack8(ow, of);
#pragma unroll
        for (int e = 0; e < 8; ++e) { const float gn = e < 4 ? g0[e] : g1[e - 4]; y[e] = gf[e] * sigmoidf_fast(gf[e]) * (of[e] * rs * gn); }
        *(GAS v4u*)(ob + (size_t)r * RET_VW + c) = pack8f(y);
    }
}


__device__ __forceinline__ void meta_fixup(Frame& F, const float* Hmeta, bf16* XB, float* ssq) {
    __syncthreads();
    if (F.MISC[4] != 0u) {
        __builtin_amdgcn_fence(__ATOMIC_ACQUIRE, "agent"); asm volatile("s_waitcnt vmcnt(0)" ::: "memory");
        for (int row = F.wave; row < NB * NMETA; row += NWAVES) { const float* hrow = Hmeta + (size_t)row * DM; bf16* xrow = XB + (size_t)(MTOK + row) * DM; float s = 0.f;
#pragma unroll 4
            for (int j = 0; j < 16; ++j) { const int e = (F.lane + 64 * j) * 4; const f32x4 v = *(const GAS f32x4*)(hrow + e);
                s += (v.x * v.x + v.y * v.y) + (v.z * v.z + v.w * v.w); v2u w; w.x = pk2(v.x, v.y); w.y = pk2(v.z, v.w); *(GAS v2u*)(xrow + e) = w; }
            s = wave_sum(s);
            if (F.lane == 0) ssq[MTOK + row] = s; }
        __syncthreads();
        if (F.tid == 0) F.MISC[4] = 0u;
    }
    __syncthreads();
}

__global__ void __launch_bounds__(NTHREADS, 2) hybrid_fwd(Args args) {
    extern __shared__ __attribute__((aligned(16))) unsigned char lds_raw[];
    Frame F;
    F.lds = (LAS unsigned char*)lds_raw;
    F.MISC = (volatile LAS unsigned*)(F.lds + MISC_OFF);
    F.tid = threadIdx.x; F.lane = F.tid & 63; F.wave = __builtin_amdgcn_readfirstlane(F.tid >> 6);
    F.G = gridDim.x; F.ws = args.ws;
    if (F.tid < 64) F.MISC[F.tid] = 0u;
    __syncthreads();
    unsigned* ctl = (unsigned*)(F.ws + WS_CTL);
#if !MK_PER_PHASE
    const XcdBarrier bar = xcd_barrier_post(ctl + CW_BAR, F.MISC + 8);
#define GRID_BAR() xcd_barrier(bar)
#else
#define GRID_BAR() do { } while (0)
#endif
    const int lo = args.ph_lo, hi = args.ph_hi;
#ifndef PHASE_MASK
#define PHASE_MASK 0xFFF
#endif
#define IN(k) ((((PHASE_MASK) >> (k)) & 1) && lo <= (k) && (k) < hi)
#define BOTH(k) (IN(k) && IN((k) + 1))
#ifndef REPEAT_MASK
#define REPEAT_MASK 0
#endif
#define REPS(k) (1 + (((REPEAT_MASK) >> (k)) & 1))
    unsigned char* ws = F.ws;
    bf16* XB = (bf16*)(ws + WS_XB); float* Htok = args.out; float* Hmeta = (float*)(ws + WS_HMETA); bf16* Z = (bf16*)(ws + WS_Z); bf16* Y0 = (bf16*)(ws + WS_Y0); bf16* Y1 = (bf16*)(ws + WS_Y1);
    float* SSQ0 = (float*)(ws + WS_SSQ0); float* SSQ1 = (float*)(ws + WS_SSQ1); float* SSQ2 = (float*)(ws + WS_SSQ2); float* SSQ3 = (float*)(ws + WS_SSQ3);
    const int c = (int)blockIdx.x;

    if (IN(0)) { for (int rep = 0; rep < REPS(0); ++rep) p0_prologue(F, args); if (BOTH(0)) GRID_BAR(); }
    if (IN(1)) {
        pg8::Gemm g{XB, (const bf16*)(ws + WS_WIN0), MP, 41 * 256, DM}; pg8::StaticOrder S; S.init(MP, 41 * 256, DM, F.G, c);
        pg8::EpiIn0 E{Z, (float*)(ws + WS_FBUF), SSQ0};
        pg8::gemm_phase<pg8::EpiIn0, pg8::StaticOrder, true, true>(F.lds, g, S, E); if (REPS(1) > 1) { pg8::gemm_phase<pg8::EpiIn0, pg8::StaticOrder, true, true>(F.lds, g, S, E); }
        if (BOTH(1)) GRID_BAR();
    }
    if (IN(2)) { p2_mixer0(F, args, 0); if (REPS(2) > 1) { GRID_BAR(); p2_mixer0(F, args, 1); } if (BOTH(2)) GRID_BAR(); }
    if (IN(3)) {
        pg8::Gemm g{Y0, (const bf16*)(ws + WS_WOUT0), MP, DM, DM}; pg8::SplitMetaOrder S; S.init2(DM, DM, F.G, c, ctl + CW_TK3, F.MISC + 4);
        pg8::EpiRes E{Htok, Hmeta, XB, SSQ1, DM / 64};
        pg8::gemm_phase<pg8::EpiRes, pg8::SplitMetaOrder, true, true>(F.lds, g, S, E);
        meta_fixup(F, Hmeta, XB, SSQ1);
        if (BOTH(3)) GRID_BAR();
    }
    if (IN(4)) {
        pg8::Gemm g{XB, (const bf16*)(ws + WS_WGU0), MP, 2 * DFF, DM}; pg8::StaticOrder S; S.init(MP, 2 * DFF, DM, F.G, c);
        pg8::EpiGU E{Z, SSQ1};
        pg8::gemm_phase<pg8::EpiGU, pg8::StaticOrder, true, true>(F.lds, g, S, E); if (REPS(4) > 1) { pg8::gemm_phase<pg8::EpiGU, pg8::StaticOrder, true, true>(F.lds, g, S, E); }
        if (BOTH(4)) GRID_BAR();
    }
    if (IN(5)) {
        pg8::Gemm g{Z, (const bf16*)(ws + WS_WD0), MP, DM, DFF}; pg8::SplitMetaOrder S; S.init2(DM, DFF, F.G, c, ctl + CW_TK5, F.MISC + 4);
        pg8::EpiRes E{Htok, Hmeta, XB, SSQ2, DFF / 64};
        pg8::gemm_phase<pg8::EpiRes, pg8::SplitMetaOrder, true, true>(F.lds, g, S, E);
        meta_fixup(F, Hmeta, XB, SSQ2);
        if (BOTH(5)) GRID_BAR();
    }
    if (IN(6)) {
        pg8::Gemm g{XB, (const bf16*)(ws + WS_WIN1), MP, RET_IN, DM}; pg8::StaticOrder S; S.init(MP, RET_IN, DM, F.G, c);
        pg8::EpiIn1 E{Z, SSQ2};
        pg8::gemm_phase<pg8::EpiIn1, pg8::StaticOrder, true, true>(F.lds, g, S, E); if (REPS(6) > 1) { pg8::gemm_phase<pg8::EpiIn1, pg8::StaticOrder, true, true>(F.lds, g, S, E); }
        if (BOTH(6)) GRID_BAR();
    }
    if (IN(7)) { p7_retention(F, args, true); if (REPS(7) > 1) p7_retention(F, args, false); if (BOTH(7)) GRID_BAR(); }
    if (IN(8)) { p8_gate(F, args); if (BOTH(8)) GRID_BAR(); }
    if (IN(9)) {
        pg8::Gemm g{Y1, (const bf16*)(ws + WS_WOUT1), MTOK, DM, RET_VW}; pg8::StaticOrder S; S.init(MTOK, DM, RET_VW, F.G, c);
        pg8::EpiRes E{Htok, Hmeta, XB, SSQ3, RET_VW / 64};
        pg8::gemm_phase<pg8::EpiRes, pg8::StaticOrder, true, true>(F.lds, g, S, E);
        if (BOTH(9)) GRID_BAR();
    }
    if (IN(10)) {
        pg8::Gemm g{XB, (const bf16*)(ws + WS_WGU1), MTOK, 2 * DFF, DM}; pg8::StaticOrder S; S.init(MTOK, 2 * DFF, DM, F.G, c);
        pg8::EpiGU E{Z, SSQ3};
        pg8::gemm_phase<pg8::EpiGU, pg8::StaticOrder, true, true>(F.lds, g, S, E); if (REPS(10) > 1) { pg8::gemm_phase<pg8::EpiGU, pg8::StaticOrder, true, true>(F.lds, g, S, E); }
        if (BOTH(10)) GRID_BAR();
    }
    if (IN(11)) {
        pg8::Gemm g{Z, (const bf16*)(ws + WS_WD1), MTOK, DM, DFF}; pg8::StaticOrder S; S.init(MTOK, DM, DFF, F.G, c);
        pg8::EpiFinal E{args.out};
        pg8::gemm_phase<pg8::EpiFinal, pg8::StaticOrder, true, true>(F.lds, g, S, E);
    }
#undef IN
#undef BOTH
}

extern "C" void kernel_launch(void* const* d_in, const int* in_sizes, int n_in, void* d_out, int out_size, void* d_ws, size_t ws_size, hipStream_t stream) {
    static int grid = 0;
    if (grid == 0) {
        if (n_in != 23 || in_sizes[0] != MTOK * DM || out_size != MTOK * DM || ws_size < WS_END) { fprintf(stderr, "kernel_launch: unexpected shapes (n_in %d, in0 %d, out %d, ws %zu < %zu); nothing launched\n", n_in, n_in > 0 ? in_sizes[0] : -1, out_size, ws_size, (size_t)WS_END); grid = -1; return; }
        int dev = 0, cus = 0, per_cu = 0;
        if (hipGetDevice(&dev) != hipSuccess || hipDeviceGetAttribute(&cus, hipDeviceAttributeMultiprocessorCount, dev) != hipSuccess) { fprintf(stderr, "kernel_launch: device query failed\n"); grid = -1; return; }
        if (hipFuncSetAttribute((const void*)hybrid_fwd, hipFuncAttributeMaxDynamicSharedMemorySize, LDS_BYTES) != hipSuccess) { fprintf(stderr, "kernel_launch: hipFuncSetAttribute failed\n"); grid = -1; return; }
        if (hipOccupancyMaxActiveBlocksPerMultiprocessor(&per_cu, (const void*)hybrid_fwd, NTHREADS, LDS_BYTES) != hipSuccess || per_cu < 1) { fprintf(stderr, "kernel_launch: occupancy query reports %d workgroups per CU\n", per_cu); }
        (void)hipGetLastError();
        grid = cus;
    }
    if (grid < 0) return;
    if (hipMemsetAsync((char*)d_ws + WS_CTL, 0, CTL_ZERO_BYTES, stream) != hipSuccess) { fprintf(stderr, "kernel_launch: memset failed\n"); return; }
    Args a{};
    for (int i = 0; i < 23; ++i) a.in[i] = (const float*)d_in[i];
    a.out = (float*)d_out; a.ws = (unsigned char*)d_ws;
#if MK_PER_PHASE
    for (int p = 0; p < NPHASES; ++p) { a.ph_lo = p; a.ph_hi = p + 1; hipLaunchKernelGGL(hybrid_fwd, dim3(grid), dim3(NTHREADS), LDS_BYTES, stream, a); }
#else
    a.ph_lo = 0; a.ph_hi = NPHASES;
    hipLaunchKernelGGL(hybrid_fwd, dim3(grid), dim3(NTHREADS), LDS_BYTES, stream, a);
#endif
    const hipError_t le = hipPeekAtLastError();
    if (le != hipSuccess) fprintf(stderr, "kernel_launch: launch failed: %s\n", hipGetErrorName(le));
}
```

Baseline: 15.47 ms.

## Stage weight transposes through LDS, defer conversions, use transpose reads in attention/retention

Rewrites the weight transpose/convert routine to stage 64-wide tiles through per-wave LDS and write coalesced 16-byte rows, and moves most weight conversions out of the prologue into separate conversion items (likely overlapped with later phases). The FoX attention item is restructured: V stays in natural layout and is read with ds_read_b64_tr_b16, S is computed transposed so each lane owns one query row (scalar running max/sum), and the P-matrix round trip through LDS is removed. Retention state updates also switch to hand-written transposed LDS reads. This removes strided scalar LDS writes and uncoalesced global stores, in exchange for inline assembly with hard-coded offsets and more complex scheduling.

```diff
diff --git a/kernel.hip b/kernel.hip
--- a/kernel.hip
+++ b/kernel.hip
@@ -428,26 +428,33 @@
     return v;
 }
 
-template <int MODE, int KC>
-__device__ __forceinline__ void p0_tr(const float* W, int K, int N, const float* gain, bf16* WT, int item, int lane) {
-    const int nnb = (N + 255) / 256, kc = item / nnb, nb = item - kc * nnb, k0 = kc * KC;
-    const int n = nb * 256 + 4 * lane; const bool ok = n < N;
-    const int d0 = MODE == 0 ? n : (MODE == 1 ? 256 * (n >> 7) + (n & 127) : 256 * (n >> 7) + 128 + (n & 127));
-    const float* src = W + (size_t)k0 * N + (ok ? n : 0); bf16* dst = WT + (size_t)d0 * K + k0;
-    f32x4 va[8], vb[8];
-#define P0_LOAD(v, k8) do { _Pragma("unroll") for (int j = 0; j < 8; ++j) v[j] = *(const GAS f32x4*)(src + (size_t)((k8) * 8 + j) * N); } while (0)
-#define P0_STORE(v, k8) do { if (gain) { _Pragma("unroll") for (int j = 0; j < 8; ++j) v[j] *= gain[k0 + (k8) * 8 + j]; } \
-        if (ok) { _Pragma("unroll") for (int c = 0; c < 4; ++c) { v4u o; o.x = pk2(v[0][c], v[1][c]); o.y = pk2(v[2][c], v[3][c]); o.z = pk2(v[4][c], v[5][c]); o.w = pk2(v[6][c], v[7][c]); \
-            *(GAS v4u*)(dst + (size_t)c * K + (k8) * 8) = o; } } } while (0)
-    P0_LOAD(va, 0);
-    for (int k8 = 0; k8 < KC / 8; k8 += 2) {
-        P0_LOAD(vb, k8 + 1);
-        P0_STORE(va, k8);
-        if (k8 + 2 < KC / 8) P0_LOAD(va, k8 + 2);
-        P0_STORE(vb, k8 + 1);
-    }
-#undef P0_LOAD
-#undef P0_STORE
+template <int MODE, int KCH>
+__device__ __forceinline__ void p0_tr(const float* W, int K, int N, const float* gain, bf16* WT, LAS unsigned* tile, int item, int lane) {
+    const int nnb = (N + 63) / 64, kc = item / nnb, nb = item - kc * nnb, k0 = kc * KCH, n0 = nb * 64;
+    const int kq = lane >> 4, nq = lane & 15; const int n = n0 + 4 * nq; const bool ok = n < N;
+    const float* src = W + (size_t)(k0 + 2 * kq) * N + (ok ? n : 0);
+    const int nr = lane >> 3, kch = lane & 7;
+#pragma unroll 1
+    for (int sub = 0; sub < KCH / 64; ++sub) {
+        const int kb = k0 + 64 * sub;
+#pragma unroll
+        for (int half = 0; half < 2; ++half) {
+            f32x4 v[4][2];
+#pragma unroll
+            for (int i = 0; i < 4; ++i) { const float* p = src + (size_t)(64 * sub + 32 * half + 8 * i) * N; v[i][0] = *(const GAS f32x4*)p; v[i][1] = *(const GAS f32x4*)(p + N); }
+#pragma unroll
+            for (int i = 0; i < 4; ++i) { float g0 = 1.f, g1 = 1.f; if (gain) { g0 = gain[kb + 32 * half + 8 * i + 2 * kq]; g1 = gain[kb + 32 * half + 8 * i + 2 * kq + 1]; }
+#pragma unroll
+                for (int c = 0; c < 4; ++c) tile[(4 * nq + c) * 33 + 16 * half + 4 * i + kq] = pk2(v[i][0][c] * g0, v[i][1][c] * g1); }
+        }
+        LDS_WAIT(); asm volatile("" ::: "memory");
+#pragma unroll
+        for (int st = 0; st < 8; ++st) { const int row = 8 * st + nr; const LAS unsigned* tp = tile + row * 33 + 4 * kch;
+            v4u o; o.x = tp[0]; o.y = tp[1]; o.z = tp[2]; o.w = tp[3];
+            const int ng = n0 + row; const int drow = MODE == 0 ? ng : (MODE == 1 ? 256 * (ng >> 7) + (ng & 127) : 256 * (ng >> 7) + 128 + (ng & 127));
+            if (ng < N) *(GAS v4u*)(WT + (size_t)drow * K + kb + 8 * kch) = o; }
+        LDS_WAIT(); asm volatile("" ::: "memory");
+    }
 }
 __device__ __forceinline__ void p0_row(Frame& F, const float* x, const float* meta, float* out, int r) {
     float* hrow = h_row(out, F.ws, r); bf16* xrow = (bf16*)(F.ws + WS_XB) + (size_t)r * DM;
@@ -462,26 +469,38 @@
     s = wave_sum(s);
     if (F.lane == 0) ((float*)(F.ws + WS_SSQ0))[r] = s;
 }
+constexpr int P0_KC = 256;
+constexpr int CV_G = 172 * (DM / P0_KC), CV_D = 64 * (DFF / P0_KC), CV_IN1 = 384 * (DM / P0_KC), CV_O1 = 64 * (RET_VW / P0_KC);
+constexpr int CV_FINE = 2 * (2 * CV_G + CV_D) + CV_IN1 + CV_O1;
+constexpr int CV_PER = 32, N_CONV = (CV_FINE + CV_PER - 1) / CV_PER;
+struct ConvPtrs { const float *wg, *wu, *wd, *win1, *wo1, *fnorm, *cnorm; };
+__device__ __forceinline__ void conv_fine_b2(unsigned char* ws, LAS unsigned* tile, const ConvPtrs P, int it, int lane) {
+    int r = it;
+    if (r < CV_G) { p0_tr<1, P0_KC>(P.wg, DM, DFF, P.fnorm, (bf16*)(ws + WS_WGU0), tile, r, lane); return; } r -= CV_G;
+    if (r < CV_G) { p0_tr<2, P0_KC>(P.wu, DM, DFF, P.fnorm, (bf16*)(ws + WS_WGU0), tile, r, lane); return; } r -= CV_G;
+    if (r < CV_D) { p0_tr<0, P0_KC>(P.wd, DFF, DM, nullptr, (bf16*)(ws + WS_WD0), tile, r, lane); return; } r -= CV_D;
+    if (r < CV_IN1) { p0_tr<0, P0_KC>(P.win1, DM, RET_IN, P.cnorm, (bf16*)(ws + WS_WIN1), tile, r, lane); return; } r -= CV_IN1;
+    if (r < CV_O1) { p0_tr<0, P0_KC>(P.wo1, RET_VW, DM, nullptr, (bf16*)(ws + WS_WOUT1), tile, r, lane); return; } r -= CV_O1;
+    if (r < CV_G) { p0_tr<1, P0_KC>(P.wg + (size_t)DM * DFF, DM, DFF, P.fnorm + DM, (bf16*)(ws + WS_WGU1), tile, r, lane); return; } r -= CV_G;
+    if (r < CV_G) { p0_tr<2, P0_KC>(P.wu + (size_t)DM * DFF, DM, DFF, P.fnorm + DM, (bf16*)(ws + WS_WGU1), tile, r, lane); return; } r -= CV_G;
+    p0_tr<0, P0_KC>(P.wd + (size_t)DFF * DM, DFF, DM, nullptr, (bf16*)(ws + WS_WD1), tile, r, lane);
+}
+__device__ __forceinline__ void conv_item(unsigned char* ws, LAS unsigned char* ldsb, ConvPtrs P, int ci, int wave, int lane) {
+    LAS unsigned* tile = (LAS unsigned*)(ldsb + wave * 8448);
+    for (int k = wave; k < CV_PER; k += NWAVES) { const int it = __builtin_amdgcn_readfirstlane(ci * CV_PER + k); if (it < CV_FINE) conv_fine_b2(ws, tile, P, it, lane); }
+}
 __device__ __forceinline__ void p0_prologue(Frame& F, const Args& A) {
     const int gw = __builtin_amdgcn_readfirstlane(blockIdx.x * NWAVES + F.wave), NGW = F.G * NWAVES;
     unsigned char* ws = F.ws;
-    constexpr int KC = 128;
-    constexpr int I_IN0 = 41 * (DM / KC), I_SQ = 16 * (DM / KC), I_G = 43 * (DM / KC), I_D = 16 * (DFF / KC), I_IN1 = 96 * (DM / KC), I_O1 = 16 * (RET_VW / KC), I_BD = 16 * 1;
-    constexpr int NITEMS = I_IN0 + I_SQ + 2 * (2 * I_G + I_D) + I_IN1 + I_O1 + 2 * I_BD;
+    constexpr int KC = P0_KC; LAS unsigned* tile = (LAS unsigned*)(F.lds + F.wave * 8448);
+    constexpr int I_IN0 = 161 * (DM / KC), I_SQ = 64 * (DM / KC), I_BD = 16 * 2;
+    constexpr int NITEMS = I_IN0 + I_SQ + 2 * I_BD;
     for (int it = gw; it < NITEMS; it += NGW) {
         int r = it;
-        if (r < I_IN0) { p0_tr<0, KC>(A.in[3], DM, AB_IN, A.in[2], (bf16*)(ws + WS_WIN0), r, F.lane); continue; } r -= I_IN0;
-        if (r < I_SQ) { p0_tr<0, KC>(A.in[14], DM, DM, nullptr, (bf16*)(ws + WS_WOUT0), r, F.lane); continue; } r -= I_SQ;
-        if (r < I_G) { p0_tr<1, KC>(A.in[20], DM, DFF, A.in[19], (bf16*)(ws + WS_WGU0), r, F.lane); continue; } r -= I_G;
-        if (r < I_G) { p0_tr<2, KC>(A.in[21], DM, DFF, A.in[19], (bf16*)(ws + WS_WGU0), r, F.lane); continue; } r -= I_G;
-        if (r < I_D) { p0_tr<0, KC>(A.in[22], DFF, DM, nullptr, (bf16*)(ws + WS_WD0), r, F.lane); continue; } r -= I_D;
-        if (r < I_IN1) { p0_tr<0, KC>(A.in[16], DM, RET_IN, A.in[15], (bf16*)(ws + WS_WIN1), r, F.lane); continue; } r -= I_IN1;
-        if (r < I_O1) { p0_tr<0, KC>(A.in[18], RET_VW, DM, nullptr, (bf16*)(ws + WS_WOUT1), r, F.lane); continue; } r -= I_O1;
-        if (r < I_G) { p0_tr<1, KC>(A.in[20] + (size_t)DM * DFF, DM, DFF, A.in[19] + DM, (bf16*)(ws + WS_WGU1), r, F.lane); continue; } r -= I_G;
-        if (r < I_G) { p0_tr<2, KC>(A.in[21] + (size_t)DM * DFF, DM, DFF, A.in[19] + DM, (bf16*)(ws + WS_WGU1), r, F.lane); continue; } r -= I_G;
-        if (r < I_D) { p0_tr<0, KC>(A.in[22] + (size_t)DFF * DM, DFF, DM, nullptr, (bf16*)(ws + WS_WD1), r, F.lane); continue; } r -= I_D;
-        if (r < I_BD) { const int blk = r; p0_tr<0, KC>(A.in[7] + (size_t)blk * 16384, 128, 128, nullptr, (bf16*)(ws + WS_WAT) + (size_t)blk * 16384, 0, F.lane); continue; } r -= I_BD;
-        { const int blk = r; p0_tr<0, KC>(A.in[9] + (size_t)blk * 16384, 128, 128, nullptr, (bf16*)(ws + WS_WXT) + (size_t)blk * 16384, 0, F.lane); }
+        if (r < I_IN0) { p0_tr<0, KC>(A.in[3], DM, AB_IN, A.in[2], (bf16*)(ws + WS_WIN0), tile, r, F.lane); continue; } r -= I_IN0;
+        if (r < I_SQ) { p0_tr<0, KC>(A.in[14], DM, DM, nullptr, (bf16*)(ws + WS_WOUT0), tile, r, F.lane); continue; } r -= I_SQ;
+        if (r < I_BD) { const int blk = r >> 1; p0_tr<0, 128>(A.in[7] + (size_t)blk * 16384, 128, 128, nullptr, (bf16*)(ws + WS_WAT) + (size_t)blk * 16384, tile, r & 1, F.lane); continue; } r -= I_BD;
+        { const int blk = r >> 1; p0_tr<0, 128>(A.in[9] + (size_t)blk * 16384, 128, 128, nullptr, (bf16*)(ws + WS_WXT) + (size_t)blk * 16384, tile, r & 1, F.lane); }
     }
     for (int m = gw; m < MP; m += NGW) p0_row(F, A.in[0], A.in[1], A.out, m);
 }
@@ -568,14 +587,13 @@
     __syncthreads();
 }
 
-constexpr int AT_KT = 0, AT_KT_STRIDE = 272, AT_VT = 17408, AT_VT_STRIDE = 144, AT_PS = 35840, AT_PS_STRIDE = 144, AT_CUM = 72704, AT_SCAN = 90112;
+constexpr int AT_KT = 0, AT_STRIDE = 272, AT_VN = 17408, AT_CUM = 34816, AT_SCAN = 52224;
 __device__ __forceinline__ float log_sigmoid(float x) { return fminf(x, 0.f) - log1pf(__expf(-fabsf(x))); }
 __device__ __forceinline__ void attn_item(Frame& F, const Args& A, int b, int h, int j) {
     const bf16* z0 = (const bf16*)(F.ws + WS_Z); bf16* y0 = (bf16*)(F.ws + WS_Y0); const float* fbuf = (const float*)(F.ws + WS_FBUF);
     const int tid = F.tid, lane = F.lane, w = F.wave, fr = lane & 15, fq = lane >> 4;
     LAS unsigned char* lds = F.lds;
     LAS float* CUM = (LAS float*)(lds + AT_CUM); LAS float* SCAN = (LAS float*)(lds + AT_SCAN);
-    LAS unsigned char* PSw = lds + AT_PS + w * (32 * AT_PS_STRIDE);
     constexpr float LOG2E = 1.4426950408889634f;
     const int nT = NMETA + 256 * j;
     { const float bf_h = A.in[4][h];
@@ -593,7 +611,7 @@
       for (int e = 0; e < 9; ++e) { const int t = 9 * tid + e; if (t < nT) CUM[t + 240] = (off + loc[e]) * LOG2E; }
       if (tid < 240) CUM[tid] = 0.f;
       __syncthreads(); }
-    bf16x8 qf[2][4]; float bq[2][4];
+    bf16x8 qf[2][4]; float bq[2];
     const int ubase = 256 * j + 32 * w;
 #pragma unroll
     for (int m = 0; m < 2; ++m) {
@@ -611,18 +629,17 @@
 #pragma unroll
             for (int e = 0; e < 8; ++e) o[e] = qv[ks][e] * rs * A.in[12][32 * ks + 8 * fq + e];
             const v4u pk = pack8f(o); qf[m][ks] = __builtin_bit_cast(bf16x8, pk); }
-#pragma unroll
-        for (int g = 0; g < 4; ++g) bq[m][g] = CUM[ubase + 16 * m + 4 * fq + g];
-    }
-    f32x4 O[2][8]; float mrow[2][4], lrow[2][4];
+        bq[m] = CUM[u];
+    }
+    f32x4 O[2][8]; float mrow[2], lrow[2];
 #pragma unroll
     for (int m = 0; m < 2; ++m) {
 #pragma unroll
         for (int dt = 0; dt < 8; ++dt) O[m][dt] = (f32x4){0.f, 0.f, 0.f, 0.f};
-#pragma unroll
-        for (int g = 0; g < 4; ++g) { mrow[m][g] = -1e30f; lrow[m][g] = 0.f; } }
+        mrow[m] = -1e30f; lrow[m] = 0.f; }
     const int imax = 4 * j + 3;
     const int skey = tid >> 3, sdc = (tid & 7) * 16;
+    const unsigned vbase = (unsigned)(size_t)lds + AT_VN + (4u * fq + ((unsigned)(lane & 15) >> 2)) * AT_STRIDE + 8u * (unsigned)(lane & 3);
     v4u kreg[2], vreg[2];
     { const int t = 64 * 3 + skey - 240; const int r = row_of(b, t < 0 ? 0 : t); const bf16* kp = z0 + (size_t)r * AB_Z + 6144 + 128 * h + sdc; const bf16* vp = z0 + (size_t)r * AB_Z + 8192 + 128 * h + sdc;
       kreg[0] = *(const GAS v4u*)(kp); kreg[1] = *(const GAS v4u*)(kp + 8); vreg[0] = *(const GAS v4u*)(vp); vreg[1] = *(const GAS v4u*)(vp + 8); }
@@ -640,12 +657,10 @@
           { const f32x4 g0 = *(const GAS f32x4*)(A.in[13] + sdc), g1 = *(const GAS f32x4*)(A.in[13] + sdc + 4), g2 = *(const GAS f32x4*)(A.in[13] + sdc + 8), g3 = *(const GAS f32x4*)(A.in[13] + sdc + 12);
 #pragma unroll
           for (int e = 0; e < 4; ++e) { o0[e] = kv[e] * rs * g0[e]; o0[4 + e] = kv[4 + e] * rs * g1[e]; o1[e] = kv[8 + e] * rs * g2[e]; o1[4 + e] = kv[12 + e] * rs * g3[e]; } }
-          *(LAS v4u*)(lds + AT_KT + skey * AT_KT_STRIDE + sdc * 2) = pack8f(o0);
-          *(LAS v4u*)(lds + AT_KT + skey * AT_KT_STRIDE + sdc * 2 + 16) = pack8f(o1);
-          const unsigned vw[8] = {vreg[0].x, vreg[0].y, vreg[0].z, vreg[0].w, vreg[1].x, vreg[1].y, vreg[1].z, vreg[1].w};
-#pragma unroll
-          for (int e = 0; e < 8; ++e) { *(LAS unsigned short*)(lds + AT_VT + (sdc + 2 * e) * AT_VT_STRIDE + skey * 2) = (unsigned short)(vw[e] & 0xffffu);
-              *(LAS unsigned short*)(lds + AT_VT + (sdc + 2 * e + 1) * AT_VT_STRIDE + skey * 2) = (unsigned short)(vw[e] >> 16); } }
+          *(LAS v4u*)(lds + AT_KT + skey * AT_STRIDE + sdc * 2) = pack8f(o0);
+          *(LAS v4u*)(lds + AT_KT + skey * AT_STRIDE + sdc * 2 + 16) = pack8f(o1);
+          *(LAS v4u*)(lds + AT_VN + skey * AT_STRIDE + sdc * 2) = vreg[0];
+          *(LAS v4u*)(lds + AT_VN + skey * AT_STRIDE + sdc * 2 + 16) = vreg[1]; }
         __syncthreads();
         if (i < imax) { const int t = 64 * (i + 1) + skey - 240; const int r = row_of(b, t); const bf16* kp = z0 + (size_t)r * AB_Z + 6144 + 128 * h + sdc; const bf16* vp = z0 + (size_t)r * AB_Z + 8192 + 128 * h + sdc;
             kreg[0] = *(const GAS v4u*)(kp); kreg[1] = *(const GAS v4u*)(kp + 8); vreg[0] = *(const GAS v4u*)(vp); vreg[1] = *(const GAS v4u*)(vp + 8); }
@@ -658,61 +673,68 @@
 #pragma unroll
             for (int nt = 0; nt < 4; ++nt)
 #pragma unroll
-                for (int ks = 0; ks < 4; ++ks) { const bf16x8 kf = *(const LAS bf16x8*)(lds + AT_KT + (16 * nt + fr) * AT_KT_STRIDE + (32 * ks + 8 * fq) * 2);
-                    S[0][nt] = mfma16(qf[0][ks], kf, S[0][nt]); S[1][nt] = mfma16(qf[1][ks], kf, S[1][nt]); }
-            float bk[4];
-#pragma unroll
-            for (int nt = 0; nt < 4; ++nt) bk[nt] = CUM[64 * i + 16 * nt + fr];
+                for (int ks = 0; ks < 4; ++ks) { const bf16x8 kf = *(const LAS bf16x8*)(lds + AT_KT + (16 * nt + fr) * AT_STRIDE + (32 * ks + 8 * fq) * 2);
+                    S[0][nt] = mfma16(kf, qf[0][ks], S[0][nt]); S[1][nt] = mfma16(kf, qf[1][ks], S[1][nt]); }
+            f32x4 bk[4];
+#pragma unroll
+            for (int nt = 0; nt < 4; ++nt) bk[nt] = *(const LAS f32x4*)(CUM + 64 * i + 16 * nt + 4 * fq);
             const bool need_mask = (i == 3) || (64 * i + 63 > ubase);
-            float alpha[2][4];
-#pragma unroll
-            for (int m = 0; m < 2; ++m)
-#pragma unroll
-                for (int g = 0; g < 4; ++g) {
-                    const int uq = ubase + 16 * m + 4 * fq + g;
-                    float mx = -__builtin_inff();
-#pragma unroll
-                    for (int nt = 0; nt < 4; ++nt) { float sv = S[m][nt][g] + (bq[m][g] - bk[nt]);
-                        if (need_mask) { const int uk = 64 * i + 16 * nt + fr; if (uk > uq || uk < 240) sv = -__builtin_inff(); }
+            bf16x8 pb[2][2];
+#pragma unroll
+            for (int m = 0; m < 2; ++m) {
+                const int uq = ubase + 16 * m + fr;
+                float mx = -__builtin_inff();
+#pragma unroll
+                for (int nt = 0; nt < 4; ++nt)
+#pragma unroll
+                    for (int g = 0; g < 4; ++g) { float sv = S[m][nt][g] + (bq[m] - bk[nt][g]);
+                        if (need_mask) { const int uk = 64 * i + 16 * nt + 4 * fq + g; if (uk > uq || uk < 240) sv = -__builtin_inff(); }
                         S[m][nt][g] = sv; mx = fmaxf(mx, sv); }
-                    mx = fmaxf(mx, __shfl_xor(mx, 1)); mx = fmaxf(mx, __shfl_xor(mx, 2)); mx = fmaxf(mx, __shfl_xor(mx, 4)); mx = fmaxf(mx, __shfl_xor(mx, 8));
-                    const float mn = fmaxf(mrow[m][g], mx);
-                    alpha[m][g] = __builtin_amdgcn_exp2f(mrow[m][g] - mn); mrow[m][g] = mn;
-                    float ps = 0.f;
-#pragma unroll
-                    for (int nt = 0; nt < 4; ++nt) { const float p = __builtin_amdgcn_exp2f(S[m][nt][g] - mn); ps += p;
-                        *(LAS unsigned short*)(PSw + (16 * m + 4 * fq + g) * AT_PS_STRIDE + (16 * nt + fr) * 2) = (unsigned short)(pk2(p, 0.f) & 0xffffu); }
-                    lrow[m][g] = lrow[m][g] * alpha[m][g] + ps;
-                }
-#pragma unroll
-            for (int m = 0; m < 2; ++m)
-#pragma unroll
-                for (int dt = 0; dt < 8; ++dt)
-#pragma unroll
-                    for (int g = 0; g < 4; ++g) O[m][dt][g] *= alpha[m][g];
-            LDS_WAIT();
-            bf16x8 pf[2][2];
-#pragma unroll
-            for (int m = 0; m < 2; ++m)
-#pragma unroll
-                for (int k2 = 0; k2 < 2; ++k2) pf[m][k2] = *(const LAS bf16x8*)(PSw + (16 * m + fr) * AT_PS_STRIDE + (32 * k2 + 8 * fq) * 2);
-#pragma unroll
-            for (int dt = 0; dt < 8; ++dt)
-#pragma unroll
-                for (int k2 = 0; k2 < 2; ++k2) { const bf16x8 vf = *(const LAS bf16x8*)(lds + AT_VT + (16 * dt + fr) * AT_VT_STRIDE + (32 * k2 + 8 * fq) * 2);
-                    O[0][dt] = mfma16(pf[0][k2], vf, O[0][dt]); O[1][dt] = mfma16(pf[1][k2], vf, O[1][dt]); }
-        }
-    }
-#pragma unroll
-    for (int m = 0; m < 2; ++m)
-#pragma unroll
-        for (int g = 0; g < 4; ++g) {
-            float l = lrow[m][g]; l += __shfl_xor(l, 1); l += __shfl_xor(l, 2); l += __shfl_xor(l, 4); l += __shfl_xor(l, 8);
-            const int t = ubase + 16 * m + 4 * fq + g - 240;
-            if (t >= 0) { const float il = 1.0f / l; bf16* op = y0 + (size_t)row_of(b, t) * DM + LRU_W + 128 * h + fr;
-#pragma unroll
-                for (int dt = 0; dt < 8; ++dt) op[16 * dt] = (bf16)(pk2(O[m][dt][g] * il, 0.f) & 0xffffu); }
-        }
+                mx = fmaxf(mx, __shfl_xor(mx, 16)); mx = fmaxf(mx, __shfl_xor(mx, 32));
+                const float mn = fmaxf(mrow[m], mx);
+                const float alpha = __builtin_amdgcn_exp2f(mrow[m] - mn); mrow[m] = mn;
+                float ps = 0.f;
+#pragma unroll
+                for (int nt = 0; nt < 4; ++nt)
+#pragma unroll
+                    for (int g = 0; g < 4; ++g) { const float p = __builtin_amdgcn_exp2f(S[m][nt][g] - mn); ps += p; S[m][nt][g] = p; }
+                lrow[m] = lrow[m] * alpha + ps;
+#pragma unroll
+                for (int dt = 0; dt < 8; ++dt) O[m][dt] *= alpha;
+#pragma unroll
+                for (int k2 = 0; k2 < 2; ++k2) { v4u pw; pw.x = pk2(S[m][2 * k2][0], S[m][2 * k2][1]); pw.y = pk2(S[m][2 * k2][2], S[m][2 * k2][3]); pw.z = pk2(S[m][2 * k2 + 1][0], S[m][2 * k2 + 1][1]); pw.w = pk2(S[m][2 * k2 + 1][2], S[m][2 * k2 + 1][3]);
+                    pb[m][k2] = __builtin_bit_cast(bf16x8, pw); }
+            }
+            { v2u vp[16]; asm volatile("ds_read_b64_tr_b16 %0, %16 offset:0 \n\tds_read_b64_tr_b16 %1, %16 offset:4352 \n\tds_read_b64_tr_b16 %2, %16 offset:8704 \n\tds_read_b64_tr_b16 %3, %16 offset:13056 \n\tds_read_b64_tr_b16 %4, %16 offset:32 \n\tds_read_b64_tr_b16 %5, %16 offset:4384 \n\tds_read_b64_tr_b16 %6, %16 offset:8736 \n\tds_read_b64_tr_b16 %7, %16 offset:13088 \n\tds_read_b64_tr_b16 %8, %16 offset:64 \n\tds_read_b64_tr_b16 %9, %16 offset:4416 \n\tds_read_b64_tr_b16 %10, %16 offset:8768 \n\tds_read_b64_tr_b16 %11, %16 offset:13120 \n\tds_read_b64_tr_b16 %12, %16 offset:96 \n\tds_read_b64_tr_b16 %13, %16 offset:4448 \n\tds_read_b64_tr_b16 %14, %16 offset:8800 \n\tds_read_b64_tr_b16 %15, %16 offset:13152 \n\ts_waitcnt lgkmcnt(0)" : "=&v"(vp[0]), "=&v"(vp[1]), "=&v"(vp[2]), "=&v"(vp[3]), "=&v"(vp[4]), "=&v"(vp[5]), "=&v"(vp[6]), "=&v"(vp[7]), "=&v"(vp[8]), "=&v"(vp[9]), "=&v"(vp[10]), "=&v"(vp[11]), "=&v"(vp[12]), "=&v"(vp[13]), "=&v"(vp[14]), "=&v"(vp[15]) : "v"(vbase) : "memory");
+              { v4u aw; aw.x = vp[0].x; aw.y = vp[0].y; aw.z = vp[1].x; aw.w = vp[1].y; const bf16x8 vfr = __builtin_bit_cast(bf16x8, aw); O[0][0] = mfma16(vfr, pb[0][0], O[0][0]); O[1][0] = mfma16(vfr, pb[1][0], O[1][0]); }
+              { v4u aw; aw.x = vp[2].x; aw.y = vp[2].y; aw.z = vp[3].x; aw.w = vp[3].y; const bf16x8 vfr = __builtin_bit_cast(bf16x8, aw); O[0][0] = mfma16(vfr, pb[0][1], O[0][0]); O[1][0] = mfma16(vfr, pb[1][1], O[1][0]); }
+              { v4u aw; aw.x = vp[4].x; aw.y = vp[4].y; aw.z = vp[5].x; aw.w = vp[5].y; const bf16x8 vfr = __builtin_bit_cast(bf16x8, aw); O[0][1] = mfma16(vfr, pb[0][0], O[0][1]); O[1][1] = mfma16(vfr, pb[1][0], O[1][1]); }
+              { v4u aw; aw.x = vp[6].x; aw.y = vp[6].y; aw.z = vp[7].x; aw.w = vp[7].y; const bf16x8 vfr = __builtin_bit_cast(bf16x8, aw); O[0][1] = mfma16(vfr, pb[0][1], O[0][1]); O[1][1] = mfma16(vfr, pb[1][1], O[1][1]); }
+              { v4u aw; aw.x = vp[8].x; aw.y = vp[8].y; aw.z = vp[9].x; aw.w = vp[9].y; const bf16x8 vfr = __builtin_bit_cast(bf16x8, aw); O[0][2] = mfma16(vfr, pb[0][0], O[0][2]); O[1][2] = mfma16(vfr, pb[1][0], O[1][2]); }
+              { v4u aw; aw.x = vp[10].x; aw.y = vp[10].y; aw.z = vp[11].x; aw.w = vp[11].y; const bf16x8 vfr = __builtin_bit_cast(bf16x8, aw); O[0][2] = mfma16(vfr, pb[0][1], O[0][2]); O[1][2] = mfma16(vfr, pb[1][1], O[1][2]); }
+              { v4u aw; aw.x = vp[12].x; aw.y = vp[12].y; aw.z = vp[13].x; aw.w = vp[13].y; const bf16x8 vfr = __builtin_bit_cast(bf16x8, aw); O[0][3] = mfma16(vfr, pb[0][0], O[0][3]); O[1][3] = mfma16(vfr, pb[1][0], O[1][3]); }
+              { v4u aw; aw.x = vp[14].x; aw.y = vp[14].y; aw.z = vp[15].x; aw.w = vp[15].y; const bf16x8 vfr = __builtin_bit_cast(bf16x8, aw); O[0][3] = mfma16(vfr, pb[0][1], O[0][3]); O[1][3] = mfma16(vfr, pb[1][1], O[1][3]); }
+            }
+            { v2u vp[16]; asm volatile("ds_read_b64_tr_b16 %0, %16 offset:128 \n\tds_read_b64_tr_b16 %1, %16 offset:4480 \n\tds_read_b64_tr_b16 %2, %16 offset:8832 \n\tds_read_b64_tr_b16 %3, %16 offset:13184 \n\tds_read_b64_tr_b16 %4, %16 offset:160 \n\tds_read_b64_tr_b16 %5, %16 offset:4512 \n\tds_read_b64_tr_b16 %6, %16 offset:8864 \n\tds_read_b64_tr_b16 %7, %16 offset:13216 \n\tds_read_b64_tr_b16 %8, %16 offset:192 \n\tds_read_b64_tr_b16 %9, %16 offset:4544 \n\tds_read_b64_tr_b16 %10, %16 offset:8896 \n\tds_read_b64_tr_b16 %11, %16 offset:13248 \n\tds_read_b64_tr_b16 %12, %16 offset:224 \n\tds_read_b64_tr_b16 %13, %16 offset:4576 \n\tds_read_b64_tr_b16 %14, %16 offset:8928 \n\tds_read_b64_tr_b16 %15, %16 offset:13280 \n\ts_waitcnt lgkmcnt(0)" : "=&v"(vp[0]), "=&v"(vp[1]), "=&v"(vp[2]), "=&v"(vp[3]), "=&v"(vp[4]), "=&v"(vp[5]), "=&v"(vp[6]), "=&v"(vp[7]), "=&v"(vp[8]), "=&v"(vp[9]), "=&v"(vp[10]), "=&v"(vp[11]), "=&v"(vp[12]), "=&v"(vp[13]), "=&v"(vp[14]), "=&v"(vp[15]) : "v"(vbase) : "memory");
+              { v4u aw; aw.x = vp[0].x; aw.y = vp[0].y; aw.z = vp[1].x; aw.w = vp[1].y; const bf16x8 vfr = __builtin_bit_cast(bf16x8, aw); O[0][4] = mfma16(vfr, pb[0][0], O[0][4]); O[1][4] = mfma16(vfr, pb[1][0], O[1][4]); }
+              { v4u aw; aw.x = vp[2].x; aw.y = vp[2].y; aw.z = vp[3].x; aw.w = vp[3].y; const bf16x8 vfr = __builtin_bit_cast(bf16x8, aw); O[0][4] = mfma16(vfr, pb[0][1], O[0][4]); O[1][4] = mfma16(vfr, pb[1][1], O[1][4]); }
+              { v4u aw; aw.x = vp[4].x; aw.y = vp[4].y; aw.z = vp[5].x; aw.w = vp[5].y; const bf16x8 vfr = __builtin_bit_cast(bf16x8, aw); O[0][5] = mfma16(vfr, pb[0][0], O[0][5]); O[1][5] = mfma16(vfr, pb[1][0], O[1][5]); }
+              { v4u aw; aw.x = vp[6].x; aw.y = vp[6].y; aw.z = vp[7].x; aw.w = vp[7].y; const bf16x8 vfr = __builtin_bit_cast(bf16x8, aw); O[0][5] = mfma16(vfr, pb[0][1], O[0][5]); O[1][5] = mfma16(vfr, pb[1][1], O[1][5]); }
+              { v4u aw; aw.x = vp[8].x; aw.y = vp[8].y; aw.z = vp[9].x; aw.w = vp[9].y; const bf16x8 vfr = __builtin_bit_cast(bf16x8, aw); O[0][6] = mfma16(vfr, pb[0][0], O[0][6]); O[1][6] = mfma16(vfr, pb[1][0], O[1][6]); }
+              { v4u aw; aw.x = vp[10].x; aw.y = vp[10].y; aw.z = vp[11].x; aw.w = vp[11].y; const bf16x8 vfr = __builtin_bit_cast(bf16x8, aw); O[0][6] = mfma16(vfr, pb[0][1], O[0][6]); O[1][6] = mfma16(vfr, pb[1][1], O[1][6]); }
+              { v4u aw; aw.x = vp[12].x; aw.y = vp[12].y; aw.z = vp[13].x; aw.w = vp[13].y; const bf16x8 vfr = __builtin_bit_cast(bf16x8, aw); O[0][7] = mfma16(vfr, pb[0][0], O[0][7]); O[1][7] = mfma16(vfr, pb[1][0], O[1][7]); }
+              { v4u aw; aw.x = vp[14].x; aw.y = vp[14].y; aw.z = vp[15].x; aw.w = vp[15].y; const bf16x8 vfr = __builtin_bit_cast(bf16x8, aw); O[0][7] = mfma16(vfr, pb[0][1], O[0][7]); O[1][7] = mfma16(vfr, pb[1][1], O[1][7]); }
+            }
+        }
+    }
+#pragma unroll
+    for (int m = 0; m < 2; ++m) {
+        float l = lrow[m]; l += __shfl_xor(l, 16); l += __shfl_xor(l, 32);
+        const int t = ubase + 16 * m + fr - 240;
+        if (t >= 0) { const float il = 1.0f / l; bf16* op = y0 + (size_t)row_of(b, t) * DM + LRU_W + 128 * h + 4 * fq;
+#pragma unroll
+            for (int dt = 0; dt < 8; ++dt) { v2u o; o.x = pk2(O[m][dt][0] * il, O[m][dt][1] * il); o.y = pk2(O[m][dt][2] * il, O[m][dt][3] * il); *(GAS v2u*)(op + 16 * dt) = o; } }
+    }
     __syncthreads();
 }
 
@@ -726,25 +748,42 @@
 __device__ __forceinline__ void p2_mixer0(Frame& F, const Args& A, int rep) {
     gu32* qctr = (gu32*)(F.ws + WS_CTL) + CW_Q2 + 64 * rep;
     constexpr int N_LRU = NB * 16, N_ATT = NB * FOX_H * 17;
+    constexpr int RB = (N_ATT / 3) < (N_CONV / 2) ? (N_ATT / 3) : (N_CONV / 2), REM_ATT = N_ATT - 3 * RB, REM_CONV = N_CONV - 2 * RB;
     int item = p2_fetch(F, qctr);
     while (item < N_LRU) { lru_item(F, A, item >> 4, item & 15); item = p2_fetch(F, qctr); }
-    while (item < N_LRU + N_ATT) { const int a = item - N_LRU; const int j = 16 - a / 64, bh = a % 64; attn_item(F, A, bh >> 4, bh & 15, j); item = p2_fetch(F, qctr); }
-}
-
-constexpr int RT_QS = 0, RT_QS_STRIDE = 528, RT_KN = 33792, RT_KT = 67584, RT_T_STRIDE = 144, RT_VT = 104448, RT_SS = 122880;
-static_assert(RT_SS + 64 * RT_T_STRIDE <= MISC_OFF, "retention LDS map");
+    while (item < N_LRU + N_ATT + N_CONV) {
+        const int y = item - N_LRU; int att = -1, cv = -1;
+        if (y < 5 * RB) { const int blk = y / 5, sl = y - 5 * blk; if (sl == 1 || sl == 3) cv = 2 * blk + (sl >> 1); else att = 3 * blk + (sl >> 1); }
+        else { const int y2 = y - 5 * RB; if (y2 < REM_ATT) att = 3 * RB + y2; else cv = 2 * RB + (y2 - REM_ATT); }
+        if (rep != 0) cv = -2;
+        Frame G = F; { int tz = F.tid; asm volatile("" : "+v"(tz)); G.tid = tz; G.lane = tz & 63; G.wave = __builtin_amdgcn_readfirstlane(tz >> 6); }
+        if (att >= 0) { const int j = 16 - att / 64, bh = att % 64; attn_item(G, A, bh >> 4, bh & 15, j); }
+        else if (cv >= 0) { const ConvPtrs CP{A.in[20], A.in[21], A.in[22], A.in[16], A.in[18], A.in[19], A.in[15]}; conv_item(G.ws, G.lds, CP, cv, G.wave, G.lane); }
+        item = p2_fetch(F, qctr);
+    }
+}
+
+constexpr int RT_SQ = 528, RT_SV = 272, RT_SS_STRIDE = 144;
+constexpr int RT_QS = 0, RT_KN = 33792, RT_VN = 67584, RT_VS = 84992, RT_SS = 102400;
+static_assert(RT_KN == 64 * RT_SQ && RT_VN == RT_KN + 64 * RT_SQ && RT_VS == RT_VN + 64 * RT_SV && RT_SS == RT_VS + 64 * RT_SV && RT_SS + 64 * RT_SS_STRIDE <= MISC_OFF, "retention LDS map");
 __device__ __forceinline__ int ret_row(int b, int c, int idx) { return c == 0 ? (idx < 48 ? -1 : MMETA + NMETA * b + (idx - 48)) : b * SEQ + 64 * (c - 1) + idx; }
 __device__ __forceinline__ void ret_item(Frame& F, const Args& A, int b, int h, int es, bool accum) {
     const bf16* z1 = (const bf16*)(F.ws + WS_Z); bf16* ob = (bf16*)(F.ws + WS_Y1); float* ssqo = (float*)(F.ws + WS_SSQO);
     const int tid = F.tid, lane = F.lane, w = F.wave, fr = lane & 15, fq = lane >> 4;
     LAS unsigned char* lds = F.lds;
     const float lg = log1pf(-exp2f(-5.0f - (float)h)) * 1.4426950408889634f;
-    const float cdec = exp2f(lg * 64.0f);
+    const float cdec = __builtin_amdgcn_exp2f(lg * 64.0f);
     f32x4 Sacc[16];
 #pragma unroll
     for (int dt = 0; dt < 16; ++dt) Sacc[dt] = (f32x4){0.f, 0.f, 0.f, 0.f};
     const int qrow = tid >> 5, qd = (tid & 31) * 8;
     const int vrow = tid >> 4, ve = (tid & 15) * 8;
+    const float kd0 = __builtin_amdgcn_exp2f(lg * (float)(63 - vrow)), kd1 = __builtin_amdgcn_exp2f(lg * (float)(31 - vrow));
+    const unsigned lbase = (unsigned)(size_t)lds;
+    const unsigned trq = (unsigned)((lane & 15) >> 2), trp = (unsigned)(lane & 3);
+    const unsigned kbase = lbase + RT_KN + (8u * fq + trq) * RT_SQ + 8u * trp;
+    const unsigned vbase = lbase + RT_VN + (8u * fq + trq) * RT_SV + 32u * w + 8u * trp;
+    const unsigned vsbase = vbase + (RT_VS - RT_VN);
     v4u qreg[4], kreg[4], vreg[2];
     const size_t qcol = (size_t)h * RET_QK + qd, kcol = 4096 + (size_t)h * RET_QK + qd, vcol = 8192 + (size_t)h * RET_V + 128 * es + ve;
 #define RT_PREFETCH(c) do { \
@@ -758,32 +797,28 @@
         __syncthreads();
 #pragma unroll
         for (int k = 0; k < 4; ++k) { const int m = qrow + 16 * k;
-            *(LAS v4u*)(lds + RT_QS + m * RT_QS_STRIDE + qd * 2) = qreg[k];
-            *(LAS v4u*)(lds + RT_KN + m * RT_QS_STRIDE + qd * 2) = kreg[k];
-            float kf[8]; unpack8(kreg[k], kf); const float kd = exp2f(lg * (float)(63 - m));
-#pragma unroll
-            for (int e = 0; e < 8; e += 2) { const unsigned pk = pk2(kf[e] * kd, kf[e + 1] * kd);
-                *(LAS unsigned short*)(lds + RT_KT + (qd + e) * RT_T_STRIDE + m * 2) = (unsigned short)(pk & 0xffffu);
-                *(LAS unsigned short*)(lds + RT_KT + (qd + e + 1) * RT_T_STRIDE + m * 2) = (unsigned short)(pk >> 16); } }
-#pragma unroll
-        for (int k = 0; k < 2; ++k) { const int m = vrow + 32 * k; const unsigned vw[4] = {vreg[k].x, vreg[k].y, vreg[k].z, vreg[k].w};
-#pragma unroll
-            for (int e = 0; e < 4; ++e) { *(LAS unsigned short*)(lds + RT_VT + (ve + 2 * e) * RT_T_STRIDE + m * 2) = (unsigned short)(vw[e] & 0xffffu);
-                *(LAS unsigned short*)(lds + RT_VT + (ve + 2 * e + 1) * RT_T_STRIDE + m * 2) = (unsigned short)(vw[e] >> 16); } }
+            *(LAS v4u*)(lds + RT_QS + m * RT_SQ + qd * 2) = qreg[k];
+            *(LAS v4u*)(lds + RT_KN + m * RT_SQ + qd * 2) = kreg[k]; }
+#pragma unroll
+        for (int k = 0; k < 2; ++k) { const int m = vrow + 32 * k; float vf8[8]; unpack8(vreg[k], vf8); const float kd = k == 0 ? kd0 : kd1;
+            *(LAS v4u*)(lds + RT_VN + m * RT_SV + ve * 2) = vreg[k];
+#pragma unroll
+            for (int e = 0; e < 8; ++e) vf8[e] *= kd;
+            *(LAS v4u*)(lds + RT_VS + m * RT_SV + ve * 2) = pack8f(vf8); }
         __syncthreads();
         if (c < 64) RT_PREFETCH(c + 1);
         { const int it = w >> 1, mt0 = 2 * (w & 1);
           f32x4 sacc[2] = {(f32x4){0.f, 0.f, 0.f, 0.f}, (f32x4){0.f, 0.f, 0.f, 0.f}};
 #pragma unroll
-          for (int ks = 0; ks < 8; ++ks) { const bf16x8 a = *(const LAS bf16x8*)(lds + RT_QS + (16 * it + fr) * RT_QS_STRIDE + (32 * ks + 8 * fq) * 2);
-#pragma unroll
-              for (int q = 0; q < 2; ++q) { const bf16x8 kb = *(const LAS bf16x8*)(lds + RT_KN + (16 * (mt0 + q) + fr) * RT_QS_STRIDE + (32 * ks + 8 * fq) * 2); sacc[q] = mfma16(a, kb, sacc[q]); } }
+          for (int ks = 0; ks < 8; ++ks) { const bf16x8 a = *(const LAS bf16x8*)(lds + RT_QS + (16 * it + fr) * RT_SQ + (32 * ks + 8 * fq) * 2);
+#pragma unroll
+              for (int q = 0; q < 2; ++q) { const bf16x8 kb = *(const LAS bf16x8*)(lds + RT_KN + (16 * (mt0 + q) + fr) * RT_SQ + (32 * ks + 8 * fq) * 2); sacc[q] = mfma16(a, kb, sacc[q]); } }
 #pragma unroll
           for (int q = 0; q < 2; ++q)
 #pragma unroll
               for (int g = 0; g < 4; ++g) { const int i = 16 * it + 4 * fq + g, m = 16 * (mt0 + q) + fr; const int dd = i > m ? i - m : m - i;
-                  const float sv = sacc[q][g] * exp2f(lg * (float)dd);
-                  *(LAS unsigned short*)(lds + RT_SS + i * RT_T_STRIDE + m * 2) = (unsigned short)(pk2(sv, 0.f) & 0xffffu); } }
+                  const float sv = sacc[q][g] * __builtin_amdgcn_exp2f(lg * (float)dd);
+                  *(LAS unsigned short*)(lds + RT_SS + i * RT_SS_STRIDE + m * 2) = (unsigned short)(pk2(sv, 0.f) & 0xffffu); } }
         __syncthreads();
         f32x4 acc[4];
 #pragma unroll
@@ -793,21 +828,24 @@
             v4u bw; bw.x = pk2(Sacc[2 * kk][0], Sacc[2 * kk][1]); bw.y = pk2(Sacc[2 * kk][2], Sacc[2 * kk][3]); bw.z = pk2(Sacc[2 * kk + 1][0], Sacc[2 * kk + 1][1]); bw.w = pk2(Sacc[2 * kk + 1][2], Sacc[2 * kk + 1][3]);
             const bf16x8 bfrag = __builtin_bit_cast(bf16x8, bw);
 #pragma unroll
-            for (int mi = 0; mi < 4; ++mi) { const LAS unsigned char* qp = lds + RT_QS + (16 * mi + fr) * RT_QS_STRIDE + (32 * kk + 4 * fq) * 2;
+            for (int mi = 0; mi < 4; ++mi) { const LAS unsigned char* qp = lds + RT_QS + (16 * mi + fr) * RT_SQ + (32 * kk + 4 * fq) * 2;
                 const v2u lo = *(const LAS v2u*)(qp), hi = *(const LAS v2u*)(qp + 32);
                 v4u aw; aw.x = lo.x; aw.y = lo.y; aw.z = hi.x; aw.w = hi.y;
                 acc[mi] = mfma16(__builtin_bit_cast(bf16x8, aw), bfrag, acc[mi]); } }
 #pragma unroll
         for (int mi = 0; mi < 4; ++mi)
 #pragma unroll
-            for (int g = 0; g < 4; ++g) acc[mi][g] *= exp2f(lg * (float)(16 * mi + 4 * fq + g + 1));
-        bf16x8 vf[2];
-#pragma unroll
-        for (int k2 = 0; k2 < 2; ++k2) vf[k2] = *(const LAS bf16x8*)(lds + RT_VT + (16 * w + fr) * RT_T_STRIDE + (32 * k2 + 8 * fq) * 2);
+            for (int g = 0; g < 4; ++g) acc[mi][g] *= __builtin_amdgcn_exp2f(lg * (float)(16 * mi + 4 * fq + g + 1));
+        v2u vp[8];
+        asm volatile("ds_read_b64_tr_b16 %0, %4 offset:0 \n\tds_read_b64_tr_b16 %1, %4 offset:1088 \n\tds_read_b64_tr_b16 %2, %4 offset:8704 \n\tds_read_b64_tr_b16 %3, %4 offset:9792 \n\ts_waitcnt lgkmcnt(0)" : "=&v"(vp[0]), "=&v"(vp[1]), "=&v"(vp[2]), "=&v"(vp[3]) : "v"(vbase) : "memory");
+        asm volatile("ds_read_b64_tr_b16 %0, %4 offset:0 \n\tds_read_b64_tr_b16 %1, %4 offset:1088 \n\tds_read_b64_tr_b16 %2, %4 offset:8704 \n\tds_read_b64_tr_b16 %3, %4 offset:9792 \n\ts_waitcnt lgkmcnt(0)" : "=&v"(vp[4]), "=&v"(vp[5]), "=&v"(vp[6]), "=&v"(vp[7]) : "v"(vsbase) : "memory");
+        bf16x8 vf[2], vs[2];
+        { v4u t0; t0.x = vp[0].x; t0.y = vp[0].y; t0.z = vp[1].x; t0.w = vp[1].y; vf[0] = __builtin_bit_cast(bf16x8, t0); v4u t1; t1.x = vp[4].x; t1.y = vp[4].y; t1.z = vp[5].x; t1.w = vp[5].y; vs[0] = __builtin_bit_cast(bf16x8, t1); }
+        { v4u t0; t0.x = vp[2].x; t0.y = vp[2].y; t0.z = vp[3].x; t0.w = vp[3].y; vf[1] = __builtin_bit_cast(bf16x8, t0); v4u t1; t1.x = vp[6].x; t1.y = vp[6].y; t1.z = vp[7].x; t1.w = vp[7].y; vs[1] = __builtin_bit_cast(bf16x8, t1); }
 #pragma unroll
         for (int mi = 0; mi < 4; ++mi)
 #pragma unroll
-            for (int k2 = 0; k2 < 2; ++k2) { const bf16x8 a = *(const LAS bf16x8*)(lds + RT_SS + (16 * mi + fr) * RT_T_STRIDE + (32 * k2 + 8 * fq) * 2); acc[mi] = mfma16(a, vf[k2], acc[mi]); }
+            for (int k2 = 0; k2 < 2; ++k2) { const bf16x8 a = *(const LAS bf16x8*)(lds + RT_SS + (16 * mi + fr) * RT_SS_STRIDE + (32 * k2 + 8 * fq) * 2); acc[mi] = mfma16(a, vf[k2], acc[mi]); }
         if (c > 0) {
 #pragma unroll
             for (int mi = 0; mi < 4; ++mi)
@@ -818,9 +856,47 @@
                     if (fr == 0 && accum) atomicAdd(ssqo + (size_t)r * 16 + h, sq); }
         }
 #pragma unroll
-        for (int dt = 0; dt < 16; ++dt) { Sacc[dt] *= cdec;
-#pragma unroll
-            for (int k2 = 0; k2 < 2; ++k2) { const bf16x8 a = *(const LAS bf16x8*)(lds + RT_KT + (16 * dt + fr) * RT_T_STRIDE + (32 * k2 + 8 * fq) * 2); Sacc[dt] = mfma16(a, vf[k2], Sacc[dt]); } }
+        for (int dt = 0; dt < 16; ++dt) Sacc[dt] *= cdec;
+        { v2u kp[16]; asm volatile("ds_read_b64_tr_b16 %0, %16 offset:0 \n\tds_read_b64_tr_b16 %1, %16 offset:2112 \n\tds_read_b64_tr_b16 %2, %16 offset:16896 \n\tds_read_b64_tr_b16 %3, %16 offset:19008 \n\tds_read_b64_tr_b16 %4, %16 offset:32 \n\tds_read_b64_tr_b16 %5, %16 offset:2144 \n\tds_read_b64_tr_b16 %6, %16 offset:16928 \n\tds_read_b64_tr_b16 %7, %16 offset:19040 \n\tds_read_b64_tr_b16 %8, %16 offset:64 \n\tds_read_b64_tr_b16 %9, %16 offset:2176 \n\tds_read_b64_tr_b16 %10, %16 offset:16960 \n\tds_read_b64_tr_b16 %11, %16 offset:19072 \n\tds_read_b64_tr_b16 %12, %16 offset:96 \n\tds_read_b64_tr_b16 %13, %16 offset:2208 \n\tds_read_b64_tr_b16 %14, %16 offset:16992 \n\tds_read_b64_tr_b16 %15, %16 offset:19104 \n\ts_waitcnt lgkmcnt(0)" : "=&v"(kp[0]), "=&v"(kp[1]), "=&v"(kp[2]), "=&v"(kp[3]), "=&v"(kp[4]), "=&v"(kp[5]), "=&v"(kp[6]), "=&v"(kp[7]), "=&v"(kp[8]), "=&v"(kp[9]), "=&v"(kp[10]), "=&v"(kp[11]), "=&v"(kp[12]), "=&v"(kp[13]), "=&v"(kp[14]), "=&v"(kp[15]) : "v"(kbase) : "memory");
+          { v4u aw; aw.x = kp[0].x; aw.y = kp[0].y; aw.z = kp[1].x; aw.w = kp[1].y; Sacc[0] = mfma16(__builtin_bit_cast(bf16x8, aw), vs[0], Sacc[0]); }
+          { v4u aw; aw.x = kp[2].x; aw.y = kp[2].y; aw.z = kp[3].x; aw.w = kp[3].y; Sacc[0] = mfma16(__builtin_bit_cast(bf16x8, aw), vs[1], Sacc[0]); }
+          { v4u aw; aw.x = kp[4].x; aw.y = kp[4].y; aw.z = kp[5].x; aw.w = kp[5].y; Sacc[1] = mfma16(__builtin_bit_cast(bf16x8, aw), vs[0], Sacc[1]); }
+          { v4u aw; aw.x = kp[6].x; aw.y = kp[6].y; aw.z = kp[7].x; aw.w = kp[7].y; Sacc[1] = mfma16(__builtin_bit_cast(bf16x8, aw), vs[1], Sacc[1]); }
+          { v4u aw; aw.x = kp[8].x; aw.y = kp[8].y; aw.z = kp[9].x; aw.w = kp[9].y; Sacc[2] = mfma16(__builtin_bit_cast(bf16x8, aw), vs[0], Sacc[2]); }
+          { v4u aw; aw.x = kp[10].x; aw.y = kp[10].y; aw.z = kp[11].x; aw.w = kp[11].y; Sacc[2] = mfma16(__builtin_bit_cast(bf16x8, aw), vs[1], Sacc[2]); }
+          { v4u aw; aw.x = kp[12].x; aw.y = kp[12].y; aw.z = kp[13].x; aw.w = kp[13].y; Sacc[3] = mfma16(__builtin_bit_cast(bf16x8, aw), vs[0], Sacc[3]); }
+          { v4u aw; aw.x = kp[14].x; aw.y = kp[14].y; aw.z = kp[15].x; aw.w = kp[15].y; Sacc[3] = mfma16(__builtin_bit_cast(bf16x8, aw), vs[1], Sacc[3]); }
+        }
+        { v2u kp[16]; asm volatile("ds_read_b64_tr_b16 %0, %16 offset:128 \n\tds_read_b64_tr_b16 %1, %16 offset:2240 \n\tds_read_b64_tr_b16 %2, %16 offset:17024 \n\tds_read_b64_tr_b16 %3, %16 offset:19136 \n\tds_read_b64_tr_b16 %4, %16 offset:160 \n\tds_read_b64_tr_b16 %5, %16 offset:2272 \n\tds_read_b64_tr_b16 %6, %16 offset:17056 \n\tds_read_b64_tr_b16 %7, %16 offset:19168 \n\tds_read_b64_tr_b16 %8, %16 offset:192 \n\tds_read_b64_tr_b16 %9, %16 offset:2304 \n\tds_read_b64_tr_b16 %10, %16 offset:17088 \n\tds_read_b64_tr_b16 %11, %16 offset:19200 \n\tds_read_b64_tr_b16 %12, %16 offset:224 \n\tds_read_b64_tr_b16 %13, %16 offset:2336 \n\tds_read_b64_tr_b16 %14, %16 offset:17120 \n\tds_read_b64_tr_b16 %15, %16 offset:19232 \n\ts_waitcnt lgkmcnt(0)" : "=&v"(kp[0]), "=&v"(kp[1]), "=&v"(kp[2]), "=&v"(kp[3]), "=&v"(kp[4]), "=&v"(kp[5]), "=&v"(kp[6]), "=&v"(kp[7]), "=&v"(kp[8]), "=&v"(kp[9]), "=&v"(kp[10]), "=&v"(kp[11]), "=&v"(kp[12]), "=&v"(kp[13]), "=&v"(kp[14]), "=&v"(kp[15]) : "v"(kbase) : "memory");
+          { v4u aw; aw.x = kp[0].x; aw.y = kp[0].y; aw.z = kp[1].x; aw.w = kp[1].y; Sacc[4] = mfma16(__builtin_bit_cast(bf16x8, aw), vs[0], Sacc[4]); }
+          { v4u aw; aw.x = kp[2].x; aw.y = kp[2].y; aw.z = kp[3].x; aw.w = kp[3].y; Sacc[4] = mfma16(__builtin_bit_cast(bf16x8, aw), vs[1], Sacc[4]); }
+          { v4u aw; aw.x = kp[4].x; aw.y = kp[4].y; aw.z = kp[5].x; aw.w = kp[5].y; Sacc[5] = mfma16(__builtin_bit_cast(bf16x8, aw), vs[0], Sacc[5]); }
+          { v4u aw; aw.x = kp[6].x; aw.y = kp[6].y; aw.z = kp[7].x; aw.w = kp[7].y; Sacc[5] = mfma16(__builtin_bit_cast(bf16x8, aw), vs[1], Sacc[5]); }
+          { v4u aw; aw.x = kp[8].x; aw.y = kp[8].y; aw.z = kp[9].x; aw.w = kp[9].y; Sacc[6] = mfma16(__builtin_bit_cast(bf16x8, aw), vs[0], Sacc[6]); }
+          { v4u aw; aw.x = kp[10].x; aw.y = kp[10].y; aw.z = kp[11].x; aw.w = kp[11].y; Sacc[6] = mfma16(__builtin_bit_cast(bf16x8, aw), vs[1], Sacc[6]); }
+          { v4u aw; aw.x = kp[12].x; aw.y = kp[12].y; aw.z = kp[13].x; aw.w = kp[13].y; Sacc[7] = mfma16(__builtin_bit_cast(bf16x8, aw), vs[0], Sacc[7]); }
+          { v4u aw; aw.x = kp[14].x; aw.y = kp[14].y; aw.z = kp[15].x; aw.w = kp[15].y; Sacc[7] = mfma16(__builtin_bit_cast(bf16x8, aw), vs[1], Sacc[7]); }
+        }
+        { v2u kp[16]; asm volatile("ds_read_b64_tr_b16 %0, %16 offset:256 \n\tds_read_b64_tr_b16 %1, %16 offset:2368 \n\tds_read_b64_tr_b16 %2, %16 offset:17152 \n\tds_read_b64_tr_b16 %3, %16 offset:19264 \n\tds_read_b64_tr_b16 %4, %16 offset:288 \n\tds_read_b64_tr_b16 %5, %16 offset:2400 \n\tds_read_b64_tr_b16 %6, %16 offset:17184 \n\tds_read_b64_tr_b16 %7, %16 offset:19296 \n\tds_read_b64_tr_b16 %8, %16 offset:320 \n\tds_read_b64_tr_b16 %9, %16 offset:2432 \n\tds_read_b64_tr_b16 %10, %16 offset:17216 \n\tds_read_b64_tr_b16 %11, %16 offset:19328 \n\tds_read_b64_tr_b16 %12, %16 offset:352 \n\tds_read_b64_tr_b16 %13, %16 offset:2464 \n\tds_read_b64_tr_b16 %14, %16 offset:17248 \n\tds_read_b64_tr_b16 %15, %16 offset:19360 \n\ts_waitcnt lgkmcnt(0)" : "=&v"(kp[0]), "=&v"(kp[1]), "=&v"(kp[2]), "=&v"(kp[3]), "=&v"(kp[4]), "=&v"(kp[5]), "=&v"(kp[6]), "=&v"(kp[7]), "=&v"(kp[8]), "=&v"(kp[9]), "=&v"(kp[10]), "=&v"(kp[11]), "=&v"(kp[12]), "=&v"(kp[13]), "=&v"(kp[14]), "=&v"(kp[15]) : "v"(kbase) : "memory");
+          { v4u aw; aw.x = kp[0].x; aw.y = kp[0].y; aw.z = kp[1].x; aw.w = kp[1].y; Sacc[8] = mfma16(__builtin_bit_cast(bf16x8, aw), vs[0], Sacc[8]); }
+          { v4u aw; aw.x = kp[2].x; aw.y = kp[2].y; aw.z = kp[3].x; aw.w = kp[3].y; Sacc[8] = mfma16(__builtin_bit_cast(bf16x8, aw), vs[1], Sacc[8]); }
+          { v4u aw; aw.x = kp[4].x; aw.y = kp[4].y; aw.z = kp[5].x; aw.w = kp[5].y; Sacc[9] = mfma16(__builtin_bit_cast(bf16x8, aw), vs[0], Sacc[9]); }
+          { v4u aw; aw.x = kp[6].x; aw.y = kp[6].y; aw.z = kp[7].x; aw.w = kp[7].y; Sacc[9] = mfma16(__builtin_bit_cast(bf16x8, aw), vs[1], Sacc[9]); }
+          { v4u aw; aw.x = kp[8].x; aw.y = kp[8].y; aw.z = kp[9].x; aw.w = kp[9].y; Sacc[10] = mfma16(__builtin_bit_cast(bf16x8, aw), vs[0], Sacc[10]); }
+          { v4u aw; aw.x = kp[10].x; aw.y = kp[10].y; aw.z = kp[11].x; aw.w = kp[11].y; Sacc[10] = mfma16(__builtin_bit_cast(bf16x8, aw), vs[1], Sacc[10]); }
+          { v4u aw; aw.x = kp[12].x; aw.y = kp[12].y; aw.z = kp[13].x; aw.w = kp[13].y; Sacc[11] = mfma16(__builtin_bit_cast(bf16x8, aw), vs[0], Sacc[11]); }
+          { v4u aw; aw.x = kp[14].x; aw.y = kp[14].y; aw.z = kp[15].x; aw.w = kp[15].y; Sacc[11] = mfma16(__builtin_bit_cast(bf16x8, aw), vs[1], Sacc[11]); }
+        }
+        { v2u kp[16]; asm volatile("ds_read_b64_tr_b16 %0, %16 offset:384 \n\tds_read_b64_tr_b16 %1, %16 offset:2496 \n\tds_read_b64_tr_b16 %2, %16 offset:17280 \n\tds_read_b64_tr_b16 %3, %16 offset:19392 \n\tds_read_b64_tr_b16 %4, %16 offset:416 \n\tds_read_b64_tr_b16 %5, %16 offset:2528 \n\tds_read_b64_tr_b16 %6, %16 offset:17312 \n\tds_read_b64_tr_b16 %7, %16 offset:19424 \n\tds_read_b64_tr_b16 %8, %16 offset:448 \n\tds_read_b64_tr_b16 %9, %16 offset:2560 \n\tds_read_b64_tr_b16 %10, %16 offset:17344 \n\tds_read_b64_tr_b16 %11, %16 offset:19456 \n\tds_read_b64_tr_b16 %12, %16 offset:480 \n\tds_read_b64_tr_b16 %13, %16 offset:2592 \n\tds_read_b64_tr_b16 %14, %16 offset:17376 \n\tds_read_b64_tr_b16 %15, %16 offset:19488 \n\ts_waitcnt lgkmcnt(0)" : "=&v"(kp[0]), "=&v"(kp[1]), "=&v"(kp[2]), "=&v"(kp[3]), "=&v"(kp[4]), "=&v"(kp[5]), "=&v"(kp[6]), "=&v"(kp[7]), "=&v"(kp[8]), "=&v"(kp[9]), "=&v"(kp[10]), "=&v"(kp[11]), "=&v"(kp[12]), "=&v"(kp[13]), "=&v"(kp[14]), "=&v"(kp[15]) : "v"(kbase) : "memory");
+          { v4u aw; aw.x = kp[0].x; aw.y = kp[0].y; aw.z = kp[1].x; aw.w = kp[1].y; Sacc[12] = mfma16(__builtin_bit_cast(bf16x8, aw), vs[0], Sacc[12]); }
+          { v4u aw; aw.x = kp[2].x; aw.y = kp[2].y; aw.z = kp[3].x; aw.w = kp[3].y; Sacc[12] = mfma16(__builtin_bit_cast(bf16x8, aw), vs[1], Sacc[12]); }
+          { v4u aw; aw.x = kp[4].x; aw.y = kp[4].y; aw.z = kp[5].x; aw.w = kp[5].y; Sacc[13] = mfma16(__builtin_bit_cast(bf16x8, aw), vs[0], Sacc[13]); }
+          { v4u aw; aw.x = kp[6].x; aw.y = kp[6].y; aw.z = kp[7].x; aw.w = kp[7].y; Sacc[13] = mfma16(__builtin_bit_cast(bf16x8, aw), vs[1], Sacc[13]); }
+          { v4u aw; aw.x = kp[8].x; aw.y = kp[8].y; aw.z = kp[9].x; aw.w = kp[9].y; Sacc[14] = mfma16(__builtin_bit_cast(bf16x8, aw), vs[0], Sacc[14]); }
+          { v4u aw; aw.x = kp[10].x; aw.y = kp[10].y; aw.z = kp[11].x; aw.w = kp[11].y; Sacc[14] = mfma16(__builtin_bit_cast(bf16x8, aw), vs[1], Sacc[14]); }
+          { v4u aw; aw.x = kp[12].x; aw.y = kp[12].y; aw.z = kp[13].x; aw.w = kp[13].y; Sacc[15] = mfma16(__builtin_bit_cast(bf16x8, aw), vs[0], Sacc[15]); }
+          { v4u aw; aw.x = kp[14].x; aw.y = kp[14].y; aw.z = kp[15].x; aw.w = kp[15].y; Sacc[15] = mfma16(__builtin_bit_cast(bf16x8, aw), vs[1], Sacc[15]); }
+        }
     }
 #undef RT_PREFETCH
     __syncthreads();
```

After: 14.15 ms. 1.09x faster.
